# Performance work log

Measured on AMD Instinct MI355X. Metric: run time of the kernel, lower is better.

The kernel has to match this reference:

```python
"""Hybrid bidirectional encoder trunk: DEPTH layers of a single parallel-branch mixer sub-layer.

Each layer: h = RMSNorm(x); one combined input projection of h is partitioned into the
inputs of four token mixers (Fourier mixing, Conformer convolution module, mixture of
dilated sliding-window attentions with rotary, multi-scale centred pooling) plus one SiLU
gate path per mixer. Each mixer output is multiplied by its SiLU gate path, projected to
D_MODEL, weighted by a per-channel sigmoid merge gate computed from h, summed over mixers,
and passed through one output projection; plain residual add. A final RMSNorm follows.

Inputs: x (BATCH, SEQ, D_MODEL) float32 plus per-layer parameters stacked on a leading
DEPTH axis. Output: (BATCH, SEQ, D_MODEL).
"""
import jax, jax.numpy as jnp
from jax import lax

D_MODEL = 1024
BATCH = 8
SEQ = 4096
DEPTH = 2

N_BRANCH = 4
BRANCH_W = D_MODEL // 4
FOURIER_GROUPS = 4
FOURIER_GW = BRANCH_W // FOURIER_GROUPS
CONV_WIDTH = 31
CONV_PAD = CONV_WIDTH // 2
LN_EPS = 1e-5
HEAD_DIM = 64
HEADS_PER_GROUP = BRANCH_W // HEAD_DIM
DILATED_CFG = ((128, 1), (512, 4), (2048, 16))
N_ATT_GROUPS = len(DILATED_CFG)
ATT_QKV_W = N_ATT_GROUPS * HEADS_PER_GROUP * HEAD_DIM
ROPE_THETA = 10000.0
NEG_BIG = -1e30
POOL_SIZES = (2, 4, 8, 16)
POOL_GROUPS = len(POOL_SIZES)
POOL_GW = BRANCH_W // POOL_GROUPS
NORM_EPS = 1e-6

IN_A = BRANCH_W
IN_B = 2 * BRANCH_W
IN_C = 3 * ATT_QKV_W
IN_D = BRANCH_W
IN_VALUE = IN_A + IN_B + IN_C + IN_D
D_IN = IN_VALUE + N_BRANCH * BRANCH_W
SPLIT_POINTS = (IN_A, IN_A + IN_B, IN_A + IN_B + IN_C, IN_VALUE)


def rms_norm(x, g):
    xf = x.astype(jnp.float32)
    y = xf * lax.rsqrt(jnp.mean(xf * xf, axis=-1, keepdims=True) + NORM_EPS)
    return (y * g.astype(jnp.float32)).astype(x.dtype)


def layer_norm(x, g, b):
    xf = x.astype(jnp.float32)
    mu = jnp.mean(xf, axis=-1, keepdims=True)
    var = jnp.mean(jnp.square(xf - mu), axis=-1, keepdims=True)
    y = (xf - mu) * lax.rsqrt(var + LN_EPS)
    return (y * g.astype(jnp.float32) + b.astype(jnp.float32)).astype(x.dtype)


def rope_tables(seq):
    inv = 1.0 / (ROPE_THETA ** (jnp.arange(0, HEAD_DIM, 2, dtype=jnp.float32) / HEAD_DIM))
    ang = jnp.arange(seq, dtype=jnp.float32)[:, None] * inv[None, :]
    return jnp.cos(ang), jnp.sin(ang)


def apply_rope(t, cos, sin):
    half = t.shape[-1] // 2
    t1 = t[..., :half].astype(jnp.float32)
    t2 = t[..., half:].astype(jnp.float32)
    c = cos[None, :, None, :]
    s = sin[None, :, None, :]
    return jnp.concatenate([t1 * c - t2 * s, t2 * c + t1 * s], axis=-1).astype(t.dtype)


def fourier_mix(u, w_lin):
    B, S, _ = u.shape
    ug = u.astype(jnp.float32).reshape(B, S, FOURIER_GROUPS, FOURIER_GW)
    f = jnp.fft.fft2(ug, axes=(1, 3), norm="ortho").real
    f = f.astype(u.dtype).reshape(B, S, BRANCH_W)
    return f @ w_lin


def conformer_conv(u2, conv_w, conv_b, ln_g, ln_b, w_pw):
    a, g = jnp.split(u2, 2, axis=-1)
    u = a * jax.nn.sigmoid(g)
    y = lax.conv_general_dilated(
        u, conv_w.astype(u.dtype)[:, None, :], window_strides=(1,),
        padding=[(CONV_PAD, CONV_PAD)], dimension_numbers=("NWC", "WIO", "NWC"),
        feature_group_count=BRANCH_W) + conv_b
    y = jax.nn.silu(layer_norm(y, ln_g, ln_b))
    return y @ w_pw


def band_attention(q, k, v, half):
    N, L, H, dh = q.shape
    blk = half
    nb = -(-L // blk)
    Lp = nb * blk
    pad = Lp - L
    q = jnp.pad(q, ((0, 0), (0, pad), (0, 0), (0, 0)))
    k = jnp.pad(k, ((0, 0), (blk, pad + blk), (0, 0), (0, 0)))
    v = jnp.pad(v, ((0, 0), (blk, pad + blk), (0, 0), (0, 0)))
    qb = q.reshape(N, nb, blk, H, dh)
    kb = k.reshape(N, nb + 2, blk, H, dh)
    vb = v.reshape(N, nb + 2, blk, H, dh)
    kw = jnp.concatenate([kb[:, :-2], kb[:, 1:-1], kb[:, 2:]], axis=2)
    vw = jnp.concatenate([vb[:, :-2], vb[:, 1:-1], vb[:, 2:]], axis=2)
    s = jnp.einsum("nbqhd,nbkhd->nbhqk", qb, kw).astype(jnp.float32) * (HEAD_DIM ** -0.5)
    qi = jnp.arange(nb)[:, None, None] * blk + jnp.arange(blk)[None, :, None]
    kj = (jnp.arange(nb)[:, None, None] - 1) * blk + jnp.arange(3 * blk)[None, None, :]
    valid = (jnp.abs(qi - kj) <= half) & (kj >= 0) & (kj < L)
    s = jnp.where(valid[None, :, None], s, NEG_BIG)
    m = jnp.max(s, axis=-1, keepdims=True)
    p = jnp.exp(s - m)
    den = jnp.sum(p, axis=-1, keepdims=True)
    o = jnp.einsum("nbhqk,nbkhd->nbqhd", (p / den).astype(v.dtype), vw)
    lse = (m + jnp.log(den))[..., 0]
    o = o.reshape(N, Lp, H, dh)[:, :L]
    lse = lse.transpose(0, 1, 3, 2).reshape(N, Lp, H)[:, :L]
    return o, lse


def dilated_window_attention(q, k, v, dil, half):
    B, S, H, dh = q.shape
    L = S // dil

    def to_res(t):
        return t.reshape(B, L, dil, H, dh).transpose(0, 2, 1, 3, 4).reshape(B * dil, L, H, dh)

    o, lse = band_attention(to_res(q), to_res(k), to_res(v), half)
    o = o.reshape(B, dil, L, H, dh).transpose(0, 2, 1, 3, 4).reshape(B, S, H, dh)
    lse = lse.reshape(B, dil, L, H).transpose(0, 2, 1, 3).reshape(B, S, H)
    return o, lse


def dilated_mixture(qkv, cos, sin):
    B, S, _ = qkv.shape
    qkv = qkv.reshape(B, S, 3, N_ATT_GROUPS * HEADS_PER_GROUP, HEAD_DIM)
    q = apply_rope(qkv[:, :, 0], cos, sin).reshape(B, S, N_ATT_GROUPS, HEADS_PER_GROUP, HEAD_DIM)
    k = apply_rope(qkv[:, :, 1], cos, sin).reshape(B, S, N_ATT_GROUPS, HEADS_PER_GROUP, HEAD_DIM)
    v = qkv[:, :, 2].reshape(B, S, N_ATT_GROUPS, HEADS_PER_GROUP, HEAD_DIM)
    outs, lses = [], []
    for g, (window, dil) in enumerate(DILATED_CFG):
        o, l = dilated_window_attention(q[:, :, g], k[:, :, g], v[:, :, g], dil, window // (2 * dil))
        outs.append(o)
        lses.append(l)
    alpha = jax.nn.softmax(jnp.stack(lses, axis=0), axis=0)
    out = outs[0] * alpha[0][..., None].astype(outs[0].dtype)
    for g in range(1, N_ATT_GROUPS):
        out = out + outs[g] * alpha[g][..., None].astype(outs[g].dtype)
    return out.reshape(B, S, BRANCH_W)


def multiscale_pool(u, w_pool, pool_scale):
    B, S, _ = u.shape
    ug = u.astype(jnp.float32).reshape(B, S, POOL_GROUPS, POOL_GW)
    c = lax.cumsum(ug, axis=1)
    c = jnp.pad(c, ((0, 0), (1, 0), (0, 0), (0, 0)))
    pos = jnp.arange(S)
    outs = []
    for gi, size in enumerate(POOL_SIZES):
        lo = jnp.clip(pos - size // 2, 0, S - 1)
        hi = jnp.clip(pos + size - 1 - size // 2, 0, S - 1)
        cg = c[:, :, gi]
        win_sum = cg[:, hi + 1] - cg[:, lo]
        cnt = (hi - lo + 1).astype(jnp.float32)[None, :, None]
        outs.append(win_sum / cnt - ug[:, :, gi])
    pooled = jnp.stack(outs, axis=2).astype(u.dtype)
    y = jnp.einsum("bsgc,gcd->bsgd", pooled, w_pool).reshape(B, S, BRANCH_W)
    return y * pool_scale


def hybrid_layer(x, cos, sin, norm_g, w_in, w_fourier, conv_w, conv_b, conv_ln_g, conv_ln_b,
                 w_pw, w_pool, pool_scale, w_branch, w_gate, b_gate, w_out):
    B, S, _ = x.shape
    h = rms_norm(x, norm_g)
    z = h @ w_in
    u_a, u_b, u_c, u_d, u_gate = jnp.split(z, SPLIT_POINTS, axis=-1)
    gate_paths = jax.nn.silu(u_gate).reshape(B, S, N_BRANCH, BRANCH_W)
    branch_outs = (
        fourier_mix(u_a, w_fourier),
        conformer_conv(u_b, conv_w, conv_b, conv_ln_g, conv_ln_b, w_pw),
        dilated_mixture(u_c, cos, sin),
        multiscale_pool(u_d, w_pool, pool_scale),
    )
    merged = None
    for n, y in enumerate(branch_outs):
        y_n = (y * gate_paths[:, :, n]) @ w_branch[n]
        mg = jax.nn.sigmoid(h @ w_gate[n] + b_gate[n])
        merged = mg * y_n if merged is None else merged + mg * y_n
    return x + merged @ w_out


def setup_inputs(seed: int = 0) -> dict:
    key = jax.random.key(seed)
    ks = jax.random.split(key, 16)
    f32 = jnp.float32

    def nrm(k, shape, fan_in):
        return jax.random.normal(k, shape, f32) * (fan_in ** -0.5)

    return {
        "x": jax.random.normal(ks[0], (BATCH, SEQ, D_MODEL), f32),
        "norm_g": 1.0 + 0.05 * jax.random.normal(ks[1], (DEPTH, D_MODEL), f32),
        "w_in": nrm(ks[2], (DEPTH, D_MODEL, D_IN), D_MODEL),
        "w_fourier": nrm(ks[3], (DEPTH, BRANCH_W, BRANCH_W), BRANCH_W),
        "conv_w": nrm(ks[4], (DEPTH, CONV_WIDTH, BRANCH_W), CONV_WIDTH),
        "conv_b": 0.02 * jax.random.normal(ks[5], (DEPTH, BRANCH_W), f32),
        "conv_ln_g": 1.0 + 0.05 * jax.random.normal(ks[6], (DEPTH, BRANCH_W), f32),
        "conv_ln_b": 0.02 * jax.random.normal(ks[7], (DEPTH, BRANCH_W), f32),
        "w_pw": nrm(ks[8], (DEPTH, BRANCH_W, BRANCH_W), BRANCH_W),
        "w_pool": nrm(ks[9], (DEPTH, POOL_GROUPS, POOL_GW, POOL_GW), POOL_GW),
        "pool_scale": 1.0 + 0.1 * jax.random.normal(ks[10], (DEPTH, BRANCH_W), f32),
        "w_branch": nrm(ks[11], (DEPTH, N_BRANCH, BRANCH_W, D_MODEL), BRANCH_W),
        "w_gate": nrm(ks[12], (DEPTH, N_BRANCH, D_MODEL, D_MODEL), D_MODEL),
        "b_gate": 0.1 * jax.random.normal(ks[13], (DEPTH, N_BRANCH, D_MODEL), f32),
        "w_out": nrm(ks[14], (DEPTH, D_MODEL, D_MODEL), D_MODEL),
        "final_g": 1.0 + 0.05 * jax.random.normal(ks[15], (D_MODEL,), f32),
    }


def reference(x, norm_g, w_in, w_fourier, conv_w, conv_b, conv_ln_g, conv_ln_b, w_pw,
              w_pool, pool_scale, w_branch, w_gate, b_gate, w_out, final_g):
    cos, sin = rope_tables(x.shape[1])
    for l in range(DEPTH):
        x = hybrid_layer(x, cos, sin, norm_g[l], w_in[l], w_fourier[l], conv_w[l], conv_b[l],
                         conv_ln_g[l], conv_ln_b[l], w_pw[l], w_pool[l], pool_scale[l],
                         w_branch[l], w_gate[l], b_gate[l], w_out[l])
    return rms_norm(x, final_g)
```

## Files before the change

### kernel.hip

```cpp
#include <hip/hip_runtime.h>
#include <hip/hip_cooperative_groups.h>
#include <cstdio>
#include <cstdint>
namespace cg = cooperative_groups;

#ifndef ONE_LAUNCH
#define ONE_LAUNCH 1
#endif

typedef unsigned short bf16_t;
typedef short bf16x8 __attribute__((ext_vector_type(8)));
typedef float f32x4 __attribute__((ext_vector_type(4)));
typedef float f32x2 __attribute__((ext_vector_type(2)));
typedef unsigned u32x4 __attribute__((ext_vector_type(4)));
typedef unsigned u32x2 __attribute__((ext_vector_type(2)));

constexpr int NB = 8, SEQ = 4096, DM = 1024, MT = NB * SEQ, DIN = 4352, DEPTH = 2;
constexpr int ZA = 0, ZB = 256, ZQ = 768, ZK = 1536, ZV = 2304, ZD = 3072, ZG = 3328;
constexpr int NTHREADS = 512, NWAVES = 8;
constexpr int LDS_BYTES = 147456;

constexpr size_t WS_CTL = 0;
constexpr size_t WS_WIN = 65536;
constexpr size_t WS_WG = WS_WIN + (size_t)DEPTH * DIN * DM * 2;
constexpr size_t WS_WB = WS_WG + (size_t)DEPTH * 4096 * DM * 2;
constexpr size_t WS_WO = WS_WB + (size_t)DEPTH * 4 * 1024 * 256 * 2;
constexpr size_t WS_WF = WS_WO + (size_t)DEPTH * DM * DM * 2;
constexpr size_t WS_WPW = WS_WF + (size_t)DEPTH * 65536 * 2;
constexpr size_t WS_WPOOL = WS_WPW + (size_t)DEPTH * 65536 * 2;
constexpr size_t WS_TW = WS_WPOOL + (size_t)DEPTH * 4 * 4096 * 2;
constexpr size_t WS_RC = WS_TW + 4096 * 8;
constexpr size_t WS_RS = WS_RC + 4096 * 32 * 4;
constexpr size_t WS_RH = WS_RS + 4096 * 32 * 4;
constexpr size_t WS_H = WS_RH + 4096 * 64 * 2;
constexpr size_t WS_Z = WS_H + (size_t)MT * DM * 2;
constexpr size_t WS_P = WS_Z + (size_t)MT * DIN * 2;
constexpr size_t WS_FY = WS_P + (size_t)MT * DM * 2;
constexpr size_t WS_LSE = WS_FY + (size_t)NB * 4 * 64 * 64 * 64 * 4;
constexpr size_t WS_SS = WS_LSE + (size_t)3 * MT * 4 * 4;
constexpr size_t WS_AM = WS_SS + (size_t)DEPTH * MT * 4;
constexpr size_t WS_SH = WS_AM + (size_t)MT * 4;
constexpr size_t WS_SW = WS_SH + (size_t)MT * 4;
constexpr size_t WS_SWI = WS_SW + (size_t)DEPTH * 4096 * 4;
constexpr size_t WS_H8 = WS_SWI + (size_t)DEPTH * DIN * 4;
constexpr size_t WS_END = WS_H8 + (size_t)MT * DM;
constexpr size_t WS_FF = WS_CTL + 49152;
constexpr size_t WS_CNT = WS_CTL + 16384;

struct Args { const float* in[16]; float* out; unsigned char* ws; int ph_lo, ph_hi; };

__device__ __forceinline__ float bf2f(bf16_t v) { return __uint_as_float((unsigned)v << 16); }
__device__ __forceinline__ float bflo(unsigned w) { return __uint_as_float(w << 16); }
__device__ __forceinline__ float bfhi(unsigned w) { return __uint_as_float(w & 0xffff0000u); }
__device__ __forceinline__ bf16_t f2bf(float f) { unsigned u = __float_as_uint(f); u += 0x7fffu + ((u >> 16) & 1u); return (bf16_t)(u >> 16); }
typedef float f32x2n __attribute__((ext_vector_type(2)));
typedef __bf16 bf16x2n __attribute__((ext_vector_type(2)));
__device__ __forceinline__ unsigned pk2(float lo, float hi) { const f32x2n v = {lo, hi}; return __builtin_bit_cast(unsigned, __builtin_convertvector(v, bf16x2n)); }
__device__ __forceinline__ float sigmoidf_(float x) { return __builtin_amdgcn_rcpf(1.f + __builtin_amdgcn_exp2f(x * -1.44269504f)); }
__device__ __forceinline__ float siluf_(float x) { return x * sigmoidf_(x); }
__device__ __forceinline__ int opq(int v) { asm volatile("" : "+v"(v)); return v; }
#define TIDX opq((int)threadIdx.x)
__device__ __forceinline__ int opqs(int v) { asm volatile("" : "+s"(v)); return v; }
#define BIDX opqs((int)blockIdx.x)
__device__ __forceinline__ float row16_sum(float v) {
    v += __builtin_bit_cast(float, __builtin_amdgcn_update_dpp(0, __builtin_bit_cast(int, v), 0x128, 0xf, 0xf, false));
    v += __builtin_bit_cast(float, __builtin_amdgcn_update_dpp(0, __builtin_bit_cast(int, v), 0x124, 0xf, 0xf, false));
    v += __builtin_bit_cast(float, __builtin_amdgcn_update_dpp(0, __builtin_bit_cast(int, v), 0x122, 0xf, 0xf, false));
    v += __builtin_bit_cast(float, __builtin_amdgcn_update_dpp(0, __builtin_bit_cast(int, v), 0x121, 0xf, 0xf, false));
    return v;
}
__device__ __forceinline__ float wave_sum(float v) {
    v = row16_sum(v);
    const int vi = __builtin_bit_cast(int, v);
    return (__builtin_bit_cast(float, __builtin_amdgcn_readlane(vi, 0)) + __builtin_bit_cast(float, __builtin_amdgcn_readlane(vi, 16))) +
           (__builtin_bit_cast(float, __builtin_amdgcn_readlane(vi, 32)) + __builtin_bit_cast(float, __builtin_amdgcn_readlane(vi, 48)));
}


typedef float f32x16g __attribute__((ext_vector_type(16)));
typedef int i32x4 __attribute__((ext_vector_type(4)));
__device__ __forceinline__ f32x4 mfma16i8_g(bf16x8 a, bf16x8 b, f32x4 c) {
    i32x4 d = __builtin_amdgcn_mfma_i32_16x16x64_i8(__builtin_bit_cast(i32x4, a), __builtin_bit_cast(i32x4, b), __builtin_bit_cast(i32x4, c), 0, 0, 0);
    asm volatile("" :: "v"(a), "v"(b), "v"(d));
    return __builtin_bit_cast(f32x4, d);
}
__device__ __forceinline__ f32x4 mfma16_g(bf16x8 a, bf16x8 b, f32x4 c) {
    f32x4 d = __builtin_amdgcn_mfma_f32_16x16x32_bf16(a, b, c, 0, 0, 0);
    asm volatile("" :: "v"(a), "v"(b), "v"(d));
    return d;
}
__device__ __forceinline__ f32x16g mfma32_g(bf16x8 a, bf16x8 b, f32x16g c) {
    f32x16g d = __builtin_amdgcn_mfma_f32_32x32x16_bf16(a, b, c, 0, 0, 0);
    asm volatile("" :: "v"(a), "v"(b), "v"(d));
    return d;
}

struct Ctx {
    const float *x, *norm_g, *w_in, *w_fourier, *conv_w, *conv_b, *conv_ln_g, *conv_ln_b, *w_pw, *w_pool, *pool_scale, *w_branch, *w_gate, *b_gate, *w_out, *final_g;
    float* out;
    bf16_t *WinT, *WgT, *WbT, *WoT, *WfT, *WpwT, *WpoolT, *H, *Z, *P;
    float2* TW; float *RC, *RS, *LSE, *SS; unsigned* FY; unsigned* CNT; _Float16* RH; unsigned char* FF; unsigned* AM; float *SH, *SW; signed char *H8, *Wg8, *Win8; float* SWI;
};

constexpr int TR_WIN = (DM / 64) * (DIN / 64), TR_PER_LAYER = TR_WIN + 4 * 64 + 256 + 16 + 16 + 4;
struct TrItem { const float* W; bf16_t* WT; int K, N, kb, nb; };
__device__ __forceinline__ TrItem tr_decode(const Ctx& c, int G) {
    TrItem it; const int l = G / TR_PER_LAYER; int r = G % TR_PER_LAYER;
    if (r < TR_WIN) { it.W = c.w_in + (size_t)l * DM * DIN; it.WT = c.WinT + (size_t)l * DIN * DM; it.K = DM; it.N = DIN; }
    else { r -= TR_WIN;
        {
            if (r < 256) { const int n = r >> 6; r &= 63; it.W = c.w_branch + (size_t)(l * 4 + n) * 256 * DM; it.WT = c.WbT + (size_t)(l * 4 + n) * 1024 * 256; it.K = 256; it.N = DM; }
            else { r -= 256;
                if (r < 256) { it.W = c.w_out + (size_t)l * DM * DM; it.WT = c.WoT + (size_t)l * DM * DM; it.K = DM; it.N = DM; }
                else { r -= 256;
                    if (r < 16) { it.W = c.w_fourier + (size_t)l * 65536; it.WT = c.WfT + (size_t)l * 65536; it.K = 256; it.N = 256; }
                    else { r -= 16;
                        if (r < 16) { it.W = c.w_pw + (size_t)l * 65536; it.WT = c.WpwT + (size_t)l * 65536; it.K = 256; it.N = 256; }
                        else { r -= 16; it.W = c.w_pool + (size_t)(l * 4 + r) * 4096; it.WT = c.WpoolT + (size_t)(l * 4 + r) * 4096; it.K = 64; it.N = 64; r = 0; } } } } } }
    const int nnb = it.N / 64; it.kb = r / nnb; it.nb = r % nnb; return it;
}
__device__ __forceinline__ void convert_i8_strip(const float* W, int ldw, signed char* WT, float* SWp, float* scr) {
    const int t = TIDX, kg = t >> 6, nn = t & 63;
    float am = 0.f;
#pragma unroll 1
    for (int i0 = 0; i0 < 128; i0 += 64) {
        float v[64];
#pragma unroll
        for (int i = 0; i < 64; ++i) v[i] = W[(size_t)(kg + 8 * (i0 + i)) * ldw + nn];
#pragma unroll
        for (int i = 0; i < 64; ++i) am = fmaxf(am, fabsf(v[i]));
    }
    scr[kg * 64 + nn] = am;
    __syncthreads();
    if (t < 64) { float m = scr[t];
#pragma unroll
        for (int k = 1; k < 8; ++k) m = fmaxf(m, scr[k * 64 + t]);
        scr[512 + t] = m; SWp[t] = m * (1.f / 127.f); }
    __syncthreads();
    const float cm = scr[512 + nn], inv = cm > 0.f ? 127.f / cm : 0.f;
    __syncthreads();
    float r[8];
#pragma unroll
    for (int i = 0; i < 8; ++i) r[i] = W[(size_t)(kg + 8 * i) * ldw + nn];
#pragma unroll 1
    for (int kb = 0; kb < 16; ++kb) {
#pragma unroll
        for (int i = 0; i < 8; ++i) scr[1024 + (kg + 8 * i) * 65 + nn] = r[i] * inv + 12582912.0f;
        __syncthreads();
        if (kb + 1 < 16) {
#pragma unroll
            for (int i = 0; i < 8; ++i) r[i] = W[(size_t)((kb + 1) * 64 + kg + 8 * i) * ldw + nn]; }
        { const int on = t >> 3, kc = t & 7;
          const unsigned* sp = (const unsigned*)(scr + 1024 + (8 * kc) * 65 + on);
          u32x2 o; o.x = (sp[0] & 0xffu) | ((sp[65] & 0xffu) << 8) | ((sp[2 * 65] & 0xffu) << 16) | (sp[3 * 65] << 24);
          o.y = (sp[4 * 65] & 0xffu) | ((sp[5 * 65] & 0xffu) << 8) | ((sp[6 * 65] & 0xffu) << 16) | (sp[7 * 65] << 24);
          *(u32x2*)(WT + (size_t)on * DM + kb * 64 + 8 * kc) = o; }
        __syncthreads();
    }
}
__device__ __forceinline__ void convert_strip(const Ctx& c, float* scr, int l, int s) {
    if (s < 64) { const int n = s >> 4, cs = (s & 15) * 64;
        convert_i8_strip(c.w_gate + (size_t)(l * 4 + n) * DM * DM + cs, DM, c.Wg8 + ((size_t)l * 4096 + n * 1024 + cs) * DM, c.SW + (size_t)l * 4096 + n * 1024 + cs, scr); }
    else { const int cs = (s - 64) * 64;
        convert_i8_strip(c.w_in + (size_t)l * DM * DIN + cs, DIN, c.Win8 + ((size_t)l * DIN + cs) * DM, c.SWI + (size_t)l * DIN + cs, scr); }
}
__device__ __forceinline__ void convert_items(const Ctx& c, float* scr, int g_lo, int g_hi, int first, int stride) {
    const int t = TIDX, kk0 = t >> 6, nn = t & 63;
    int G = g_lo + first;
    if (G >= g_hi) return;
    float r[8];
    TrItem it = tr_decode(c, G);
#pragma unroll
    for (int i = 0; i < 8; ++i) r[i] = it.W[(size_t)(it.kb * 64 + kk0 + 8 * i) * it.N + it.nb * 64 + nn];
    for (;;) {
#pragma unroll
        for (int i = 0; i < 8; ++i) scr[(kk0 + 8 * i) * 65 + nn] = r[i];
        __syncthreads();
        const int Gn = G + stride; const bool more = Gn < g_hi;
        TrItem nx = it;
        if (more) { nx = tr_decode(c, Gn);
#pragma unroll
            for (int i = 0; i < 8; ++i) r[i] = nx.W[(size_t)(nx.kb * 64 + kk0 + 8 * i) * nx.N + nx.nb * 64 + nn]; }
        { const int on = t >> 3, kc = t & 7;
          const float* sp = scr + (8 * kc) * 65 + on;
          u32x4 o; o.x = pk2(sp[0], sp[65]); o.y = pk2(sp[2 * 65], sp[3 * 65]); o.z = pk2(sp[4 * 65], sp[5 * 65]); o.w = pk2(sp[6 * 65], sp[7 * 65]);
          *(u32x4*)(it.WT + (size_t)(it.nb * 64 + on) * it.K + it.kb * 64 + 8 * kc) = o; }
        __syncthreads();
        if (!more) break;
        it = nx; G = Gn;
    }
}
__device__ __forceinline__ void phase_pre(const Ctx& c, float* lds) {
    for (int s_ = BIDX; s_ < DIN / 64; s_ += gridDim.x) convert_strip(c, lds, 0, 64 + s_);
    const int gt = BIDX * NTHREADS + TIDX, NT = gridDim.x * NTHREADS;
    for (int i = gt; i < DEPTH * MT; i += NT) c.SS[i] = 0.f;
    for (int i = gt; i < MT; i += NT) c.AM[i] = 0u;
    if (gt < 4) ((unsigned*)c.FF)[gt] = 0xffffffffu;
    for (int i = gt; i < DEPTH * 128 * 16; i += NT) c.CNT[i] = 0u;
    for (int i = gt; i < 4096; i += NT) { float s, co; sincospif((float)i / 2048.f, &s, &co); c.TW[i] = make_float2(co, s); }
    for (int i = gt; i < 4096 * 32; i += NT) {
        const int pos = i >> 5, k = i & 31;
        const float inv = exp2f(-(float)k * (13.287712379549449f / 32.0f));
        double tq = (double)pos * (double)inv * 0.3183098861837907;
        tq -= 2.0 * rint(tq * 0.5);
        float s, co; sincospif((float)tq, &s, &co);
        c.RH[pos * 64 + k] = (_Float16)co; c.RH[pos * 64 + 32 + k] = (_Float16)s;
    }
}

__device__ __forceinline__ float row16_max(float v) {
    v = fmaxf(v, __builtin_bit_cast(float, __builtin_amdgcn_update_dpp(0, __builtin_bit_cast(int, v), 0x128, 0xf, 0xf, false)));
    v = fmaxf(v, __builtin_bit_cast(float, __builtin_amdgcn_update_dpp(0, __builtin_bit_cast(int, v), 0x124, 0xf, 0xf, false)));
    v = fmaxf(v, __builtin_bit_cast(float, __builtin_amdgcn_update_dpp(0, __builtin_bit_cast(int, v), 0x122, 0xf, 0xf, false)));
    v = fmaxf(v, __builtin_bit_cast(float, __builtin_amdgcn_update_dpp(0, __builtin_bit_cast(int, v), 0x121, 0xf, 0xf, false)));
    return v;
}
__device__ __forceinline__ float wave_max(float v) {
    v = row16_max(v);
    const int vi = __builtin_bit_cast(int, v);
    return fmaxf(fmaxf(__builtin_bit_cast(float, __builtin_amdgcn_readlane(vi, 0)), __builtin_bit_cast(float, __builtin_amdgcn_readlane(vi, 16))),
                 fmaxf(__builtin_bit_cast(float, __builtin_amdgcn_readlane(vi, 32)), __builtin_bit_cast(float, __builtin_amdgcn_readlane(vi, 48))));
}
__device__ __forceinline__ unsigned q8x4(f32x4 y, float inv) {
    const f32x4 m = y * inv + 12582912.0f;
    return (__float_as_uint(m[0]) & 0xffu) | ((__float_as_uint(m[1]) & 0xffu) << 8) | ((__float_as_uint(m[2]) & 0xffu) << 16) | (__float_as_uint(m[3]) << 24);
}
__device__ __forceinline__ void phase_norm_bf16(const float* xin, const float* g, bf16_t* H, signed char* H8, float* SH) {
    const int tid_ = TIDX; const int lane = tid_ & 63, wave = tid_ >> 6;
    const int gw = BIDX * NWAVES + wave, NGW = gridDim.x * NWAVES;
    f32x4 gv[4];
#pragma unroll
    for (int j = 0; j < 4; ++j) gv[j] = *(const f32x4*)(g + 4 * (lane + 64 * j));
    for (int m = gw; m < MT; m += 2 * NGW) {
        const int m2 = (m + NGW < MT) ? m + NGW : m;
        const f32x4* xr = (const f32x4*)(xin + (size_t)m * DM); const f32x4* xr2 = (const f32x4*)(xin + (size_t)m2 * DM);
        f32x4 v[4], w[4]; float s = 0.f, s2 = 0.f;
#pragma unroll
        for (int j = 0; j < 4; ++j) { v[j] = xr[lane + 64 * j]; w[j] = xr2[lane + 64 * j]; }
#pragma unroll
        for (int j = 0; j < 4; ++j) { s += v[j].x * v[j].x + v[j].y * v[j].y + v[j].z * v[j].z + v[j].w * v[j].w; s2 += w[j].x * w[j].x + w[j].y * w[j].y + w[j].z * w[j].z + w[j].w * w[j].w; }
        const float rstd = 1.0f / sqrtf(wave_sum(s) * (1.f / DM) + 1e-6f), rstd2 = 1.0f / sqrtf(wave_sum(s2) * (1.f / DM) + 1e-6f);
        float a1 = 0.f, a2 = 0.f;
#pragma unroll
        for (int j = 0; j < 4; ++j) { v[j] = v[j] * rstd * gv[j]; w[j] = w[j] * rstd2 * gv[j];
            a1 = fmaxf(a1, fmaxf(fmaxf(fabsf(v[j].x), fabsf(v[j].y)), fmaxf(fabsf(v[j].z), fabsf(v[j].w)))); a2 = fmaxf(a2, fmaxf(fmaxf(fabsf(w[j].x), fabsf(w[j].y)), fmaxf(fabsf(w[j].z), fabsf(w[j].w)))); }
        a1 = wave_max(a1); a2 = wave_max(a2);
        const float i1 = a1 > 0.f ? 127.f / a1 : 0.f, i2 = a2 > 0.f ? 127.f / a2 : 0.f;
        unsigned* q = (unsigned*)(H8 + (size_t)m * DM); unsigned* q2 = (unsigned*)(H8 + (size_t)m2 * DM);
#pragma unroll
        for (int j = 0; j < 4; ++j) q[lane + 64 * j] = q8x4(v[j], i1);
#pragma unroll
        for (int j = 0; j < 4; ++j) q2[lane + 64 * j] = q8x4(w[j], i2);
        if (lane == 0) { SH[m] = a1 * (1.f / 127.f); SH[m2] = a2 * (1.f / 127.f); }
    }
}
__device__ __forceinline__ void phase_norm_final(float* xio, const float* g) {
    const int tid_ = TIDX; const int lane = tid_ & 63, wave = tid_ >> 6;
    const int gw = BIDX * NWAVES + wave, NGW = gridDim.x * NWAVES;
    f32x4 gv[4];
#pragma unroll
    for (int j = 0; j < 4; ++j) gv[j] = *(const f32x4*)(g + 4 * (lane + 64 * j));
    for (int m = gw; m < MT; m += NGW) {
        f32x4* xr = (f32x4*)(xio + (size_t)m * DM);
        f32x4 v[4]; float s = 0.f;
#pragma unroll
        for (int j = 0; j < 4; ++j) { v[j] = xr[lane + 64 * j]; s += v[j].x * v[j].x + v[j].y * v[j].y + v[j].z * v[j].z + v[j].w * v[j].w; }
        const float rstd = 1.0f / sqrtf(wave_sum(s) * (1.f / DM) + 1e-6f);
#pragma unroll
        for (int j = 0; j < 4; ++j) xr[lane + 64 * j] = v[j] * rstd * gv[j];
    }
}

typedef float f32x16 __attribute__((ext_vector_type(16)));
typedef _Float16 h16x8 __attribute__((ext_vector_type(8)));
#define LASP __attribute__((address_space(3)))
__device__ __forceinline__ unsigned cvtpk(float lo, float hi) { return pk2(lo, hi); }
struct AttnU { int b, g, hI, d, L, r, hh, i0; };
__device__ __forceinline__ AttnU attn_decode(int u) {
    AttnU a; a.b = u / 192; const int rem = u % 192; a.g = rem >> 6; const int rem2 = rem & 63; a.hI = rem2 >> 4; const int rqb = rem2 & 15;
    a.d = 1 << (2 * a.g); a.L = SEQ / a.d; const int nqb = a.L / 256; a.r = rqb / nqb; a.hh = a.g * 4 + a.hI; a.i0 = (rqb % nqb) * 256; return a;
}
__device__ __forceinline__ void attn_phase_mfma(const Ctx& c, unsigned char* lds_raw, bool do_store) {
    LASP unsigned char* Kt = (LASP unsigned char*)lds_raw;
    LASP unsigned* Vt = (LASP unsigned*)(lds_raw + 49152);
    const int t = TIDX, lane = t & 63, wave = __builtin_amdgcn_readfirstlane(t >> 6), rq = lane & 31, h = lane >> 5;
    constexpr int NAT = NB * 192;
    const int G = gridDim.x;
    int u = BIDX;
    if (u >= NAT) return;
    u32x4 ka[3], kb2[3], va[3], vb[3], qn[4];
    h16x8 tq[4], tkc[3], tks[3];
#define ATT_PREFETCH(uu_) do { const AttnU A_ = attn_decode(uu_); \
        { const bf16_t* qr_ = c.Z + ((size_t)A_.b * SEQ + A_.r + A_.d * (A_.i0 + 32 * wave + rq)) * DIN + ZQ + A_.hh * 64 + 8 * h; \
          qn[0] = *(const u32x4*)qr_; qn[1] = *(const u32x4*)(qr_ + 16); qn[2] = *(const u32x4*)(qr_ + 32); qn[3] = *(const u32x4*)(qr_ + 48); } \
        _Pragma("unroll") for (int i = 0; i < 3; ++i) { \
            { const int id = t + 512 * i, row = id >> 2, dc = id & 3, j = A_.i0 - 64 + row; \
              ka[i] = (u32x4){0u, 0u, 0u, 0u}; kb2[i] = ka[i]; \
              if (j >= 0 && j < A_.L) { const int pos = A_.r + A_.d * j; const bf16_t* kr = c.Z + ((size_t)A_.b * SEQ + pos) * DIN + ZK + A_.hh * 64 + 8 * dc; \
                  ka[i] = *(const u32x4*)kr; kb2[i] = *(const u32x4*)(kr + 32); } } \
            { const int id = t + 512 * i, rp = id % 192, dc8 = id / 192, j0 = A_.i0 - 64 + 2 * rp; \
              va[i] = (u32x4){0u, 0u, 0u, 0u}; vb[i] = va[i]; \
              if (j0 >= 0 && j0 < A_.L) va[i] = *(const u32x4*)(c.Z + ((size_t)A_.b * SEQ + A_.r + A_.d * j0) * DIN + ZV + A_.hh * 64 + 8 * dc8); \
              if (j0 + 1 >= 0 && j0 + 1 < A_.L) vb[i] = *(const u32x4*)(c.Z + ((size_t)A_.b * SEQ + A_.r + A_.d * (j0 + 1)) * DIN + ZV + A_.hh * 64 + 8 * dc8); } } } while (0)
#define ATT_TABLES(uu_) do { const AttnU A_ = attn_decode(uu_); \
        { const _Float16* rh_ = c.RH + (A_.r + A_.d * (A_.i0 + 32 * wave + rq)) * 64 + 8 * h; \
          tq[0] = *(const h16x8*)rh_; tq[1] = *(const h16x8*)(rh_ + 16); tq[2] = *(const h16x8*)(rh_ + 32); tq[3] = *(const h16x8*)(rh_ + 48); } \
        _Pragma("unroll") for (int i = 0; i < 3; ++i) { const int id = t + 512 * i, row = id >> 2, dc = id & 3; \
            int posk = A_.r + A_.d * (A_.i0 - 64 + row); posk = posk < 0 ? 0 : (posk > SEQ - 1 ? SEQ - 1 : posk);         \
            tkc[i] = *(const h16x8*)(c.RH + posk * 64 + 8 * dc); tks[i] = *(const h16x8*)(c.RH + posk * 64 + 32 + 8 * dc); } } while (0)
    ATT_PREFETCH(u);
    for (;;) {
        ATT_TABLES(u);
        asm volatile("" ::: "memory");
        const AttnU A = attn_decode(u);
        const int b = A.b, g = A.g, hI = A.hI, d = A.d, L = A.L, r = A.r, hh = A.hh, i0 = A.i0;
        const int iq = i0 + 32 * wave + rq, posq = r + d * iq;
        const size_t tokq = (size_t)b * SEQ + posq;
        bf16_t* qrow = c.Z + tokq * DIN + ZQ + hh * 64;
        bf16x8 qf[4];
        {
            const u32x4 q0 = qn[0], q1 = qn[1], q2 = qn[2], q3 = qn[3];
            const h16x8 cav = tq[0], cbv = tq[1], sav = tq[2], sbv = tq[3];
            const float sc = 0.125f * 1.44269504f;
            u32x4 o0, o1, o2, o3;
    #pragma unroll
            for (int e = 0; e < 4; ++e) {
                const float ca_0 = (float)cav[2 * e], ca_1 = (float)cav[2 * e + 1], sa_0 = (float)sav[2 * e], sa_1 = (float)sav[2 * e + 1];
                const float cb_0 = (float)cbv[2 * e], cb_1 = (float)cbv[2 * e + 1], sb_0 = (float)sbv[2 * e], sb_1 = (float)sbv[2 * e + 1];
                const float a0 = bflo(q0[e]), a1 = bfhi(q0[e]), b0 = bflo(q2[e]), b1 = bfhi(q2[e]);
                const float e0 = bflo(q1[e]), e1 = bfhi(q1[e]), f0 = bflo(q3[e]), f1 = bfhi(q3[e]);
                o0[e] = pk2((a0 * ca_0 - b0 * sa_0) * sc, (a1 * ca_1 - b1 * sa_1) * sc);
                o2[e] = pk2((b0 * ca_0 + a0 * sa_0) * sc, (b1 * ca_1 + a1 * sa_1) * sc);
                o1[e] = pk2((e0 * cb_0 - f0 * sb_0) * sc, (e1 * cb_1 - f1 * sb_1) * sc);
                o3[e] = pk2((f0 * cb_0 + e0 * sb_0) * sc, (f1 * cb_1 + e1 * sb_1) * sc);
            }
            qf[0] = __builtin_bit_cast(bf16x8, o0); qf[1] = __builtin_bit_cast(bf16x8, o1); qf[2] = __builtin_bit_cast(bf16x8, o2); qf[3] = __builtin_bit_cast(bf16x8, o3);
        }
#pragma unroll
        for (int i = 0; i < 3; ++i) {
            const int id = t + 512 * i, row = id >> 2, dc = id & 3;
            const h16x8 kcv = tkc[i], ksv = tks[i];
            u32x4 olo, ohi;
#pragma unroll
            for (int e = 0; e < 4; ++e) {
                const float l0 = bflo(ka[i][e]), l1 = bfhi(ka[i][e]), h0 = bflo(kb2[i][e]), h1 = bfhi(kb2[i][e]);
                const float cc0 = (float)kcv[2 * e], cc1 = (float)kcv[2 * e + 1], ss0 = (float)ksv[2 * e], ss1 = (float)ksv[2 * e + 1];
                olo[e] = pk2(l0 * cc0 - h0 * ss0, l1 * cc1 - h1 * ss1);
                ohi[e] = pk2(h0 * cc0 + l0 * ss0, h1 * cc1 + l1 * ss1);
            }
            *(LASP u32x4*)(Kt + row * 128 + ((dc ^ (row & 7)) << 4)) = olo;
            *(LASP u32x4*)(Kt + row * 128 + (((4 + dc) ^ (row & 7)) << 4)) = ohi;
            const int rp = id % 192, dc8 = id / 192;
#pragma unroll
            for (int e = 0; e < 4; ++e) {
                Vt[(8 * dc8 + 2 * e) * 194 + rp] = (va[i][e] & 0xffffu) | (vb[i][e] << 16);
                Vt[(8 * dc8 + 2 * e + 1) * 194 + rp] = (va[i][e] >> 16) | (vb[i][e] & 0xffff0000u);
            }
        }
        __syncthreads();
        const int un = u + G;
        if (un < NAT) ATT_PREFETCH(un);
        asm volatile("" ::: "memory");
        f32x16 sacc[5];
    #pragma unroll
        for (int kb = 0; kb < 5; ++kb)
    #pragma unroll
            for (int e = 0; e < 16; ++e) sacc[kb][e] = 0.f;
    #pragma unroll
        for (int s4 = 0; s4 < 4; ++s4) {
    #pragma unroll
            for (int kb = 0; kb < 5; ++kb) {
                const int row = 32 * wave + 32 * kb + rq;
                const bf16x8 kf = *(const LASP bf16x8*)(Kt + row * 128 + (((2 * s4 + h) ^ (row & 7)) << 4));
                sacc[kb] = mfma32_g(kf, qf[s4], sacc[kb]);
            }
            __builtin_amdgcn_sched_barrier(0);
        }
        asm volatile("s_nop 15\n\ts_nop 15" : "+v"(sacc[0]), "+v"(sacc[1]), "+v"(sacc[2]), "+v"(sacc[3]), "+v"(sacc[4]));
        const int jbase = i0 - 64 + 32 * wave;
        float mx = -1e30f;
    #pragma unroll
        for (int kb = 0; kb < 5; ++kb)
    #pragma unroll
            for (int e = 0; e < 16; ++e) {
                const int row = (e & 3) + 8 * (e >> 2) + 4 * h, rel = 32 * kb + row - rq, j = jbase + 32 * kb + row;
                const bool valid = (rel >= 0) && (rel <= 128) && (j >= 0) && (j < L);
                const float sv = valid ? sacc[kb][e] : -1e30f;
                sacc[kb][e] = sv; mx = fmaxf(mx, sv);
            }
        mx = fmaxf(mx, __shfl_xor(mx, 32));
        float lsum = 0.f;
    #pragma unroll
        for (int kb = 0; kb < 5; ++kb)
    #pragma unroll
            for (int e = 0; e < 16; ++e) { const float p = __builtin_amdgcn_exp2f(sacc[kb][e] - mx); sacc[kb][e] = p; lsum += p; }
        lsum += __shfl_xor(lsum, 32);
        f32x16 oacc[2];
    #pragma unroll
        for (int db = 0; db < 2; ++db)
    #pragma unroll
            for (int e = 0; e < 16; ++e) oacc[db][e] = 0.f;
    #pragma unroll
        for (int kb = 0; kb < 5; ++kb)
    #pragma unroll
            for (int s2 = 0; s2 < 2; ++s2) {
                u32x4 pw;
    #pragma unroll
                for (int e = 0; e < 4; ++e) pw[e] = cvtpk(sacc[kb][8 * s2 + 2 * e], sacc[kb][8 * s2 + 2 * e + 1]);
                const bf16x8 pf = __builtin_bit_cast(bf16x8, pw);
                const int kp = (32 * wave + 32 * kb + 16 * s2 + 4 * h) >> 1;
    #pragma unroll
                for (int db = 0; db < 2; ++db) {
                    const LASP unsigned* vp = Vt + (32 * db + rq) * 194 + kp;
                    const u32x2 g0 = *(const LASP u32x2*)vp, g1 = *(const LASP u32x2*)(vp + 4);
                    const u32x4 aw = (u32x4){g0.x, g0.y, g1.x, g1.y};
                    oacc[db] = mfma32_g(__builtin_bit_cast(bf16x8, aw), pf, oacc[db]);
                }
            }
        asm volatile("s_nop 15\n\ts_nop 15" : "+v"(oacc[0]), "+v"(oacc[1]));
        if (do_store) {
            const float inv = 1.f / lsum;
    #pragma unroll
            for (int db = 0; db < 2; ++db)
    #pragma unroll
                for (int g4 = 0; g4 < 4; ++g4) {
                    const u32x2 w = (u32x2){cvtpk(oacc[db][4 * g4] * inv, oacc[db][4 * g4 + 1] * inv), cvtpk(oacc[db][4 * g4 + 2] * inv, oacc[db][4 * g4 + 3] * inv)};
                    *(u32x2*)(qrow + 32 * db + 8 * g4 + 4 * h) = w;
                }
            if (h == 0) c.LSE[((size_t)g * MT + tokq) * 4 + hI] = mx * 0.69314718f + __logf(lsum);
        }
        __syncthreads();
        if (un >= NAT) break;
        u = un;
    }
#undef ATT_PREFETCH
#undef ATT_TABLES
}

__device__ __forceinline__ f32x4 mfma16(bf16x8 a, bf16x8 b, f32x4 c) { return mfma16_g(a, b, c); }
template <int KSTEPS, int UNR = 2>
__device__ __forceinline__ void gemm64(const LASP unsigned char* Y, int kbyte0, const bf16_t* Bt, int ldb, f32x4 (&acc)[4][2], int fr, int fq) {
#pragma unroll UNR
    for (int ks = 0; ks < KSTEPS; ++ks) {
        bf16x8 bfr[2], afr[4];
#pragma unroll
        for (int n = 0; n < 2; ++n) bfr[n] = *(const bf16x8*)(Bt + (size_t)(16 * n + fr) * ldb + ks * 32 + 8 * fq);
#pragma unroll
        for (int m = 0; m < 4; ++m) afr[m] = *(const LASP bf16x8*)(Y + (16 * m + fr) * 528 + kbyte0 + (ks * 32 + 8 * fq) * 2);
#pragma unroll
        for (int m = 0; m < 4; ++m)
#pragma unroll
            for (int n = 0; n < 2; ++n) acc[m][n] = mfma16(bfr[n], afr[m], acc[m][n]);
        __builtin_amdgcn_sched_barrier(0);
    }
}
__device__ __forceinline__ bf16x8 pack8(f32x4 lo, f32x4 hi) {
    u32x4 w; w.x = cvtpk(lo[0], lo[1]); w.y = cvtpk(lo[2], lo[3]); w.z = cvtpk(hi[0], hi[1]); w.w = cvtpk(hi[2], hi[3]);
    return __builtin_bit_cast(bf16x8, w);
}
__device__ __forceinline__ bf16x8 dft_frag(int rowidx, int kbase, int fq, bool perm, int which  ) {
    float v[8];
#pragma unroll
    for (int j = 0; j < 8; ++j) {
        const int k = kbase + (perm ? (16 * (j >> 2) + 4 * fq + (j & 3)) : (8 * fq + j));
        float sn, cs; sincospif((float)((rowidx * k) & 63) * (1.f / 32.f), &sn, &cs);
        v[j] = which == 0 ? cs : (which == 1 ? sn : -sn);
    }
    u32x4 w; w.x = pk2(v[0], v[1]); w.y = pk2(v[2], v[3]); w.z = pk2(v[4], v[5]); w.w = pk2(v[6], v[7]);
    return __builtin_bit_cast(bf16x8, w);
}

__device__ __forceinline__ void fft1_phase_wave(const Ctx& c, unsigned char* lds_raw) {
    LASP unsigned char* TB = (LASP unsigned char*)lds_raw;
    LASP unsigned char* TA = (LASP unsigned char*)(lds_raw + 16384);
    const int t = TIDX, lane = t & 63, wave = __builtin_amdgcn_readfirstlane(t >> 6), fr = lane & 15, fq = lane >> 4;
#pragma unroll 1
    for (int i = 0; i < 5; ++i) {
        const int ft = wave * 5 + i;
        if (ft < 16) { const int ks = ft >> 3, n = (ft >> 1) & 3, which = ft & 1;
            *(LASP bf16x8*)(TB + (ft * 64 + lane) * 16) = dft_frag(16 * n + fr, 32 * ks, fq, false, which); }
        else { const int f2 = ft - 16, mb = f2 / 6, r6 = f2 % 6, ks = r6 / 3, which = r6 % 3;
            *(LASP bf16x8*)(TA + (f2 * 64 + lane) * 16) = dft_frag(16 * mb + fr, 32 * ks, fq, true, which); }
    }
    __syncthreads();
#define FT_B(ks_, n_, w_) (*(const LASP bf16x8*)(TB + ((((ks_) * 4 + (n_)) * 2 + (w_)) * 64 + lane) * 16))
#define FT_A(mb_, ks_, w_) (*(const LASP bf16x8*)(TA + ((((mb_) * 2 + (ks_)) * 3 + (w_)) * 64 + lane) * 16))
    const int nunits = NB * 4 * 64;
    for (int u = (int)BIDX * 8 + wave; u < nunits; u += (int)gridDim.x * 8) {
        const int s2 = u & 63, bg = u >> 6, g = bg & 3, b = bg >> 2;
        bf16x8 ua[4][2];
#pragma unroll
        for (int m = 0; m < 4; ++m)
#pragma unroll
            for (int ks = 0; ks < 2; ++ks) ua[m][ks] = *(const bf16x8*)(c.Z + (size_t)(b * SEQ + 64 * (16 * m + fr) + s2) * DIN + ZA + 64 * g + 32 * ks + 8 * fq);
        float2 twv[2][2];
#pragma unroll
        for (int mp = 0; mp < 2; ++mp)
#pragma unroll
            for (int q = 0; q < 2; ++q) twv[mp][q] = c.TW[((16 * (2 * mp + q) + fr) * s2) & 4095];
#pragma unroll 1
        for (int n = 0; n < 4; ++n) {
            f32x4 wre[4], wim[4];
#pragma unroll
            for (int m = 0; m < 4; ++m) { wre[m] = (f32x4){0.f, 0.f, 0.f, 0.f}; wim[m] = wre[m]; }
#pragma unroll
            for (int ks = 0; ks < 2; ++ks) {
                const bf16x8 cb = FT_B(ks, n, 0), sb = FT_B(ks, n, 1);
#pragma unroll
                for (int m = 0; m < 4; ++m) { wre[m] = mfma16(ua[m][ks], cb, wre[m]); wim[m] = mfma16(ua[m][ks], sb, wim[m]); }
                __builtin_amdgcn_sched_barrier(0);
            }
            asm volatile("s_nop 15\n\ts_nop 15" : "+v"(wre[0]), "+v"(wre[1]), "+v"(wre[2]), "+v"(wre[3]), "+v"(wim[0]), "+v"(wim[1]), "+v"(wim[2]), "+v"(wim[3]));
            bf16x8 bre[2], bim[2];
#pragma unroll
            for (int ks = 0; ks < 2; ++ks) { bre[ks] = pack8(wre[2 * ks], wre[2 * ks + 1]); bim[ks] = pack8(wim[2 * ks], wim[2 * ks + 1]); }
            asm volatile("s_nop 7" : "+v"(bre[0]), "+v"(bre[1]), "+v"(bim[0]), "+v"(bim[1]));
#pragma unroll
            for (int mp = 0; mp < 2; ++mp) {
                f32x4 yre[2], yin[2];
#pragma unroll
                for (int q = 0; q < 2; ++q) { yre[q] = (f32x4){0.f, 0.f, 0.f, 0.f}; yin[q] = yre[q]; }
#pragma unroll
                for (int ks = 0; ks < 2; ++ks) {
#pragma unroll
                    for (int q = 0; q < 2; ++q) { const bf16x8 ca = FT_A(2 * mp + q, ks, 0); yre[q] = mfma16(bre[ks], ca, yre[q]); yin[q] = mfma16(bim[ks], ca, yin[q]); }
                    __builtin_amdgcn_sched_barrier(0);
#pragma unroll
                    for (int q = 0; q < 2; ++q) { yre[q] = mfma16(bim[ks], FT_A(2 * mp + q, ks, 2), yre[q]); yin[q] = mfma16(bre[ks], FT_A(2 * mp + q, ks, 1), yin[q]); }
                    __builtin_amdgcn_sched_barrier(0);
                }
                asm volatile("s_nop 15\n\ts_nop 15" : "+v"(yre[0]), "+v"(yin[0]), "+v"(yre[1]), "+v"(yin[1]));
#pragma unroll
                for (int q = 0; q < 2; ++q) {
                    const int k1 = 16 * (2 * mp + q) + fr;
                    const float2 tw = twv[mp][q];
                    u32x4 wv;
#pragma unroll
                    for (int rg = 0; rg < 4; ++rg) { const float yr = yre[q][rg], yi = -yin[q][rg]; wv[rg] = pk2(yr * tw.x + yi * tw.y, yi * tw.x - yr * tw.y); }
                    *(u32x4*)(c.FY + ((size_t)(bg * 64 + k1) * 64 + s2) * 64 + 16 * n + 4 * fq) = wv;
                }
            }
        }
    }
#undef FT_A
#undef FT_B
    __syncthreads();
}

template <int KSTEPS>
__device__ __forceinline__ void gemm64_ldb(const bf16_t* Bt, int ldb, bf16x8 (&bfr)[KSTEPS][2], int fr, int fq) {
#pragma unroll
    for (int ks = 0; ks < KSTEPS; ++ks)
#pragma unroll
        for (int n = 0; n < 2; ++n) bfr[ks][n] = *(const bf16x8*)(Bt + (size_t)(16 * n + fr) * ldb + ks * 32 + 8 * fq);
}
template <int KSTEPS>
__device__ __forceinline__ void gemm64_pre(const LASP unsigned char* Y, int kbyte0, const bf16x8 (&bfr)[KSTEPS][2], f32x4 (&acc)[4][2], int fr, int fq) {
#pragma unroll
    for (int ks = 0; ks < KSTEPS; ++ks) {
        bf16x8 afr[4];
#pragma unroll
        for (int m = 0; m < 4; ++m) afr[m] = *(const LASP bf16x8*)(Y + (16 * m + fr) * 528 + kbyte0 + (ks * 32 + 8 * fq) * 2);
#pragma unroll
        for (int m = 0; m < 4; ++m)
#pragma unroll
            for (int n = 0; n < 2; ++n) acc[m][n] = mfma16(bfr[ks][n], afr[m], acc[m][n]);
        __builtin_amdgcn_sched_barrier(0);
    }
}
__device__ __forceinline__ void fft2_phase_mfma(const Ctx& c, int l, unsigned char* lds_raw) {
    LASP unsigned char* F = (LASP unsigned char*)lds_raw;
    const int t = TIDX, lane = t & 63, wave = __builtin_amdgcn_readfirstlane(t >> 6), fr = lane & 15, fq = lane >> 4, g = wave >> 1, nh = wave & 1;
    bf16x8 cF[4][2], sF[4][2];
#pragma unroll
    for (int m = 0; m < 4; ++m)
#pragma unroll
        for (int ks = 0; ks < 2; ++ks) { cF[m][ks] = dft_frag(16 * m + fr, 32 * ks, fq, false, 0); sF[m][ks] = dft_frag(16 * m + fr, 32 * ks, fq, false, 1); }
    bf16x8 bwf[8][2];
    gemm64_ldb<8>(c.WfT + (size_t)l * 65536 + (size_t)(32 * wave) * 256, 256, bwf, fr, fq);
    for (int u = BIDX; u < NB * 64; u += gridDim.x) {
        const int b = u >> 6, k1 = u & 63;
        const unsigned* src = c.FY + (size_t)((b * 4 + g) * 64 + k1) * 4096;
        u32x2 gpq[4][2];
#pragma unroll
        for (int m = 0; m < 4; ++m)
#pragma unroll
            for (int n = 0; n < 2; ++n) gpq[m][n] = *(const u32x2*)(c.Z + ((size_t)b * SEQ + k1 + 64 * (16 * m + fr)) * DIN + ZG + 32 * wave + 16 * n + 4 * fq);
#pragma unroll
        for (int nn = 0; nn < 2; ++nn) {
            const int cp = 16 * (2 * nh + nn) + fr;
            bf16x8 bre[2], bim[2];
#pragma unroll
            for (int ks = 0; ks < 2; ++ks) {
                unsigned w[8];
#pragma unroll
                for (int j = 0; j < 8; ++j) w[j] = src[(32 * ks + 8 * fq + j) * 64 + cp];
                u32x4 re, im;
#pragma unroll
                for (int e = 0; e < 4; ++e) { re[e] = (w[2 * e] & 0xffffu) | (w[2 * e + 1] << 16); im[e] = (w[2 * e] >> 16) | (w[2 * e + 1] & 0xffff0000u); }
                bre[ks] = __builtin_bit_cast(bf16x8, re); bim[ks] = __builtin_bit_cast(bf16x8, im);
            }
            f32x4 dacc[4];
#pragma unroll
            for (int m = 0; m < 4; ++m) dacc[m] = (f32x4){0.f, 0.f, 0.f, 0.f};
#pragma unroll
            for (int ks = 0; ks < 2; ++ks) {
#pragma unroll
                for (int m = 0; m < 4; ++m) dacc[m] = mfma16(bre[ks], cF[m][ks], dacc[m]);
                __builtin_amdgcn_sched_barrier(0);
#pragma unroll
                for (int m = 0; m < 4; ++m) dacc[m] = mfma16(bim[ks], sF[m][ks], dacc[m]);
                __builtin_amdgcn_sched_barrier(0);
            }
            asm volatile("s_nop 15" : "+v"(dacc[0]), "+v"(dacc[1]), "+v"(dacc[2]), "+v"(dacc[3]));
#pragma unroll
            for (int m = 0; m < 4; ++m) {
                u32x2 wv; wv.x = cvtpk(dacc[m][0] * (1.f / 512.f), dacc[m][1] * (1.f / 512.f)); wv.y = cvtpk(dacc[m][2] * (1.f / 512.f), dacc[m][3] * (1.f / 512.f));
                *(LASP u32x2*)(F + (16 * m + fr) * 528 + (g * 64 + 16 * (2 * nh + nn) + 4 * fq) * 2) = wv;
            }
        }
        __syncthreads();
        f32x4 acc[4][2];
#pragma unroll
        for (int m = 0; m < 4; ++m)
#pragma unroll
            for (int n = 0; n < 2; ++n) acc[m][n] = (f32x4){0.f, 0.f, 0.f, 0.f};
        gemm64_pre<8>(F, 0, bwf, acc, fr, fq);
#pragma unroll
        for (int m = 0; m < 4; ++m)
#pragma unroll
            for (int n = 0; n < 2; ++n) {
                const size_t tok = (size_t)b * SEQ + k1 + 64 * (16 * m + fr); const int col = 32 * wave + 16 * n + 4 * fq;
                const u32x2 gp = gpq[m][n];
                u32x2 o; o.x = cvtpk(acc[m][n][0] * siluf_(bflo(gp.x)), acc[m][n][1] * siluf_(bfhi(gp.x))); o.y = cvtpk(acc[m][n][2] * siluf_(bflo(gp.y)), acc[m][n][3] * siluf_(bfhi(gp.y)));
                *(u32x2*)(c.P + tok * DM + col) = o;
            }
        __syncthreads();
    }
}

__device__ __forceinline__ void tok_unit_mfma(const Ctx& c, int l, int u, unsigned char* lds_raw) {
    LASP float* A = (LASP float*)lds_raw;
    LASP unsigned char* Y = (LASP unsigned char*)(lds_raw + 96256);
    const int t = TIDX, lane = t & 63, wave = __builtin_amdgcn_readfirstlane(t >> 6), ch = t & 255, half = t >> 8, fr = lane & 15, fq = lane >> 4;
    const int b = u >> 6, s0 = (u & 63) * 64, tok0 = b * SEQ + s0;
    u32x4 ga[6], gg[6];
#pragma unroll
    for (int i = 0; i < 6; ++i) {
        const int id = t + 512 * i, row = id >> 5, c8 = (id & 31) * 8, sp = s0 - 15 + row;
        ga[i] = (u32x4){0u, 0u, 0u, 0u}; gg[i] = ga[i];
        if (id < 94 * 32 && sp >= 0 && sp < SEQ) { const bf16_t* zr = c.Z + (size_t)(b * SEQ + sp) * DIN + ZB + c8; ga[i] = *(const u32x4*)zr; gg[i] = *(const u32x4*)(zr + 256); }
    }
    const int cp2 = 2 * (t & 127), tg16 = (t >> 7) * 16;
    f32x2 cw[31];
#pragma unroll
    for (int w = 0; w < 31; ++w) cw[w] = *(const f32x2*)(c.conv_w + (size_t)l * 31 * 256 + w * 256 + cp2);
    const f32x2 cb = *(const f32x2*)(c.conv_b + l * 256 + cp2);
    u32x4 pr[5];
#pragma unroll
    for (int i = 0; i < 5; ++i) {
        const int id = t + 512 * i, row = id >> 5, c8 = (id & 31) * 8, sp = s0 - 8 + row;
        pr[i] = (u32x4){0u, 0u, 0u, 0u};
        if (id < 79 * 32 && sp >= 0 && sp < SEQ) pr[i] = *(const u32x4*)(c.Z + (size_t)(b * SEQ + sp) * DIN + ZD + c8);
    }
    asm volatile("" ::: "memory");
#pragma unroll
    for (int i = 0; i < 6; ++i) {
        const int id = t + 512 * i;
        if (id < 94 * 32) {
            const int row = id >> 5, c8 = (id & 31) * 8;
            const u32x4 a = ga[i], g4 = gg[i];
            f32x4 v0, v1;
            v0[0] = bflo(a.x) * sigmoidf_(bflo(g4.x)); v0[1] = bfhi(a.x) * sigmoidf_(bfhi(g4.x)); v0[2] = bflo(a.y) * sigmoidf_(bflo(g4.y)); v0[3] = bfhi(a.y) * sigmoidf_(bfhi(g4.y));
            v1[0] = bflo(a.z) * sigmoidf_(bflo(g4.z)); v1[1] = bfhi(a.z) * sigmoidf_(bfhi(g4.z)); v1[2] = bflo(a.w) * sigmoidf_(bflo(g4.w)); v1[3] = bfhi(a.w) * sigmoidf_(bfhi(g4.w));
            *(LASP f32x4*)(A + row * 256 + c8) = v0; *(LASP f32x4*)(A + row * 256 + c8 + 4) = v1;
        }
    }
    __syncthreads();
    f32x2 y[16];
#pragma unroll
    for (int cc = 0; cc < 2; ++cc) {
        f32x2 rows[38];
#pragma unroll
        for (int r = 0; r < 38; ++r) rows[r] = *(const LASP f32x2*)(A + (tg16 + cc * 8 + r) * 256 + cp2);
#pragma unroll
        for (int i = 0; i < 8; ++i) {
            f32x2 acc = cb;
#pragma unroll
            for (int w = 0; w < 31; ++w) acc = __builtin_elementwise_fma(rows[i + w], cw[w], acc);
            y[cc * 8 + i] = acc;
        }
        __builtin_amdgcn_sched_barrier(0);
    }
    bf16x8 bw[8][2];
    gemm64_ldb<8>(c.WpwT + (size_t)l * 65536 + (size_t)(32 * wave) * 256, 256, bw, fr, fq);
    u32x2 gp1[4][2];
#pragma unroll
    for (int m = 0; m < 4; ++m)
#pragma unroll
        for (int n = 0; n < 2; ++n) gp1[m][n] = *(const u32x2*)(c.Z + ((size_t)tok0 + 16 * m + fr) * DIN + ZG + 256 + 32 * wave + 16 * n + 4 * fq);
    __syncthreads();
#pragma unroll
    for (int i = 0; i < 16; ++i) *(LASP f32x2*)(A + (tg16 + i) * 256 + cp2) = y[i];
    __syncthreads();
    {
        const int seg = lane >> 4, sl = lane & 15;
        f32x4 lg[4], lb[4];
#pragma unroll
        for (int j = 0; j < 4; ++j) { lg[j] = *(const f32x4*)(c.conv_ln_g + l * 256 + 64 * j + 4 * sl); lb[j] = *(const f32x4*)(c.conv_ln_b + l * 256 + 64 * j + 4 * sl); }
#pragma unroll
        for (int it = 0; it < 2; ++it) {
            const int tk = wave * 8 + it * 4 + seg;
            f32x4 xv[4];
#pragma unroll
            for (int j = 0; j < 4; ++j) xv[j] = *(const LASP f32x4*)(A + tk * 256 + 64 * j + 4 * sl);
            const f32x4 s4 = (xv[0] + xv[1]) + (xv[2] + xv[3]);
            const float mean = row16_sum((s4[0] + s4[1]) + (s4[2] + s4[3])) * (1.f / 256.f);
#pragma unroll
            for (int j = 0; j < 4; ++j) xv[j] = xv[j] - mean;
            const f32x4 q4 = (xv[0] * xv[0] + xv[1] * xv[1]) + (xv[2] * xv[2] + xv[3] * xv[3]);
            const float rstd = __builtin_amdgcn_rsqf(row16_sum((q4[0] + q4[1]) + (q4[2] + q4[3])) * (1.f / 256.f) + 1e-5f);
#pragma unroll
            for (int j = 0; j < 4; ++j) {
                const f32x4 yv = xv[j] * rstd * lg[j] + lb[j];
                u32x2 o; o.x = cvtpk(siluf_(yv[0]), siluf_(yv[1])); o.y = cvtpk(siluf_(yv[2]), siluf_(yv[3]));
                *(LASP u32x2*)(Y + tk * 528 + (64 * j + 4 * sl) * 2) = o;
            }
        }
    }
    __syncthreads();
#pragma unroll
    for (int i = 0; i < 5; ++i) {
        const int id = t + 512 * i;
        if (id < 79 * 32) {
            const int row = id >> 5, c8 = (id & 31) * 8; const u32x4 a = pr[i];
            f32x4 v0, v1;
            v0[0] = bflo(a.x); v0[1] = bfhi(a.x); v0[2] = bflo(a.y); v0[3] = bfhi(a.y); v1[0] = bflo(a.z); v1[1] = bfhi(a.z); v1[2] = bflo(a.w); v1[3] = bfhi(a.w);
            *(LASP f32x4*)(A + row * 256 + c8) = v0; *(LASP f32x4*)(A + row * 256 + c8 + 4) = v1;
        }
    }
    const int pgi = wave >> 1, pcb = (wave & 1) * 32;
    bf16x8 pw[2][2];
    gemm64_ldb<2>(c.WpoolT + (size_t)(l * 4 + pgi) * 4096 + (size_t)pcb * 64, 64, pw, fr, fq);
    u32x2 gp3[4][2]; f32x4 psc[2];
#pragma unroll
    for (int n = 0; n < 2; ++n) {
        psc[n] = *(const f32x4*)(c.pool_scale + l * 256 + pgi * 64 + pcb + 16 * n + 4 * fq);
#pragma unroll
        for (int m = 0; m < 4; ++m) gp3[m][n] = *(const u32x2*)(c.Z + ((size_t)tok0 + 16 * m + fr) * DIN + ZG + 768 + pgi * 64 + pcb + 16 * n + 4 * fq);
    }
    {
        f32x4 acc[4][2];
#pragma unroll
        for (int m = 0; m < 4; ++m)
#pragma unroll
            for (int n = 0; n < 2; ++n) acc[m][n] = (f32x4){0.f, 0.f, 0.f, 0.f};
        gemm64_pre<8>(Y, 0, bw, acc, fr, fq);
#pragma unroll
        for (int m = 0; m < 4; ++m)
#pragma unroll
            for (int n = 0; n < 2; ++n) {
                const size_t tok = (size_t)tok0 + 16 * m + fr; const int col = 32 * wave + 16 * n + 4 * fq;
                const u32x2 gp = gp1[m][n];
                u32x2 o; o.x = cvtpk(acc[m][n][0] * siluf_(bflo(gp.x)), acc[m][n][1] * siluf_(bfhi(gp.x))); o.y = cvtpk(acc[m][n][2] * siluf_(bflo(gp.y)), acc[m][n][3] * siluf_(bfhi(gp.y)));
                *(u32x2*)(c.P + tok * DM + 256 + col) = o;
            }
    }
    __syncthreads();
    {
        const int gi = ch >> 6, sz = 2 << gi;
        float xr[47];
#pragma unroll
        for (int r = 0; r < 47; ++r) xr[r] = A[(half * 32 + r) * 256 + ch];
        float w2c[47], w4c[47], w8c[47];
#pragma unroll
        for (int r = 1; r < 47; ++r) w2c[r] = xr[r - 1] + xr[r];
#pragma unroll
        for (int r = 2; r < 46; ++r) w4c[r] = w2c[r - 1] + w2c[r + 1];
#pragma unroll
        for (int r = 4; r < 44; ++r) w8c[r] = w4c[r - 2] + w4c[r + 2];
        if (s0 == 0 || s0 == SEQ - 64) {
#pragma unroll
            for (int i = 0; i < 32; ++i) {
                const int r = i + 8, tk = half * 32 + i, sp = s0 + tk;
                const float w16 = w8c[r - 4] + w8c[r + 4];
                const float wsum = gi == 0 ? w2c[r] : (gi == 1 ? w4c[r] : (gi == 2 ? w8c[r] : w16));
                int lo = sp - sz / 2; if (lo < 0) lo = 0;
                int hi = sp + sz - 1 - sz / 2; if (hi > SEQ - 1) hi = SEQ - 1;
                *(LASP bf16_t*)(Y + tk * 528 + ch * 2) = f2bf(wsum * __builtin_amdgcn_rcpf((float)(hi - lo + 1)) - xr[r]);
            }
        } else {
            const float invsz = __uint_as_float((unsigned)(126 - gi) << 23);
#pragma unroll
            for (int i = 0; i < 32; ++i) {
                const int r = i + 8, tk = half * 32 + i;
                const float w16 = w8c[r - 4] + w8c[r + 4];
                const float wsum = gi == 0 ? w2c[r] : (gi == 1 ? w4c[r] : (gi == 2 ? w8c[r] : w16));
                *(LASP bf16_t*)(Y + tk * 528 + ch * 2) = f2bf(wsum * invsz - xr[r]);
            }
        }
    }
    __syncthreads();
    {
        f32x4 acc[4][2];
#pragma unroll
        for (int m = 0; m < 4; ++m)
#pragma unroll
            for (int n = 0; n < 2; ++n) acc[m][n] = (f32x4){0.f, 0.f, 0.f, 0.f};
        gemm64_pre<2>(Y, pgi * 128, pw, acc, fr, fq);
#pragma unroll
        for (int m = 0; m < 4; ++m)
#pragma unroll
            for (int n = 0; n < 2; ++n) {
                const size_t tok = (size_t)tok0 + 16 * m + fr; const int col = pgi * 64 + pcb + 16 * n + 4 * fq;
                const u32x2 gp = gp3[m][n]; const f32x4 ps = psc[n];
                u32x2 o; o.x = cvtpk(acc[m][n][0] * ps[0] * siluf_(bflo(gp.x)), acc[m][n][1] * ps[1] * siluf_(bfhi(gp.x))); o.y = cvtpk(acc[m][n][2] * ps[2] * siluf_(bflo(gp.y)), acc[m][n][3] * ps[3] * siluf_(bfhi(gp.y)));
                *(u32x2*)(c.P + tok * DM + 768 + col) = o;
            }
    }
    __syncthreads();
}

__device__ __forceinline__ void phase_combine(const Ctx& c) {
    const int gt = BIDX * NTHREADS + TIDX, NT = gridDim.x * NTHREADS;
    for (int idx = gt; idx < MT * 32; idx += NT) {
        const size_t m = idx >> 5; const int c8 = (idx & 31) * 8, hI = c8 >> 6;
        const float l0 = c.LSE[((size_t)0 * MT + m) * 4 + hI], l1 = c.LSE[((size_t)1 * MT + m) * 4 + hI], l2 = c.LSE[((size_t)2 * MT + m) * 4 + hI];
        const float mx = fmaxf(l0, fmaxf(l1, l2));
        const float e0 = __expf(l0 - mx), e1 = __expf(l1 - mx), e2 = __expf(l2 - mx), inv = __builtin_amdgcn_rcpf(e0 + e1 + e2);
        const float a0 = e0 * inv, a1 = e1 * inv, a2 = e2 * inv;
        const bf16_t* zr = c.Z + m * DIN;
        const u32x4 o0 = *(const u32x4*)(zr + ZQ + (0 * 4 + hI) * 64 + (c8 & 63));
        const u32x4 o1 = *(const u32x4*)(zr + ZQ + (1 * 4 + hI) * 64 + (c8 & 63));
        const u32x4 o2 = *(const u32x4*)(zr + ZQ + (2 * 4 + hI) * 64 + (c8 & 63));
        const u32x4 gp = *(const u32x4*)(zr + ZG + 512 + c8);
        u32x4 res;
#pragma unroll
        for (int q = 0; q < 4; ++q) {
            const float vlo = (a0 * bflo(o0[q]) + a1 * bflo(o1[q]) + a2 * bflo(o2[q])) * siluf_(bflo(gp[q]));
            const float vhi = (a0 * bfhi(o0[q]) + a1 * bfhi(o1[q]) + a2 * bfhi(o2[q])) * siluf_(bfhi(gp[q]));
            res[q] = pk2(vlo, vhi);
        }
        *(u32x4*)(c.P + m * DM + 512 + c8) = res;
    }
}

namespace pg8 {
#define PG8_LAS __attribute__((address_space(3)))
typedef unsigned short bf16_t;
typedef short bf16x8 __attribute__((ext_vector_type(8)));
typedef float f32x4 __attribute__((ext_vector_type(4)));
typedef unsigned u32x4 __attribute__((ext_vector_type(4)));
constexpr int BM = 256, BK = 64, HALF = 128, HTB = HALF * BK * 2  , STAGE_BYTES = 8 * HTB, NXCD = 8, WGM = 8;

__host__ __device__ __forceinline__ int lds_byte(int r, int c) { const int st = (r >> 4) * 2 + (c >> 5), rr = r & 15, cc = c & 31, ob = rr * 64 + cc * 2; return st * 1024 + (ob ^ (((ob >> 9) & 1) << 5)); }
__host__ __device__ __forceinline__ void stage_rc(int b, int& R, int& C) { const int st = b / 1024, sb = b % 1024, swz = sb ^ (((sb >> 9) & 1) << 5); R = (st >> 1) * 16 + swz / 64; C = (st & 1) * 32 + (swz % 64) / 2; }
__host__ __device__ __forceinline__ int perm32(int rho) { const int n = rho >> 4, i = rho & 15; return 8 * (i >> 2) + 4 * n + (i & 3); }

struct Unit { int pm, pn, sub; };
template <int LDA_, int LDB_, int K_, int ASUB_, int BSUB_, bool I8_ = false> struct GemmT { const bf16_t* A; const bf16_t* Bt; static constexpr int lda = LDA_, ldb = LDB_, K = K_; static constexpr size_t a_sub = ASUB_, b_sub = BSUB_; static constexpr bool i8 = I8_; };

struct StaticOrder {
    int nM, nN, nwg, G, c;
    __host__ __device__ void init(int M, int N, int G_, int c_) { nM = M / BM; nN = N / BM; nwg = nM * nN; G = G_; c = c_; }
    __host__ __device__ bool next(int i, Unit& u) const {
        const long L = (long)i * G + c; if (L >= nwg) return false;
        int wgid = (int)L; { const int q = nwg / NXCD, r = nwg % NXCD, xcd = wgid % NXCD, off = wgid / NXCD; wgid = (xcd < r ? xcd * (q + 1) : r * (q + 1) + (xcd - r) * q) + off; }
        const int nig = WGM * nN, gid = wgid / nig, fm = gid * WGM, gsz = (nM - fm) < WGM ? (nM - fm) : WGM;
        u.pm = fm + ((wgid % nig) % gsz); u.pn = (wgid % nig) / gsz; u.sub = 0; return true;
    }
    __device__ __forceinline__ void a_ready(const Unit&) const {}
    __device__ __forceinline__ void done(const Unit&) const {}
};


__device__ __forceinline__ unsigned cvt_pk_bf16(float lo, float hi) { return ::pk2(lo, hi); }
template <int ACT  > struct EpiBf16 {
    static constexpr bool PERM = true, AFTER_DRAIN = false; static_assert(ACT == 0 || ACT == 2, "EpiBf16: ACT is 0 (none) or 2 (sigmoid)");
    bf16_t* O; int ldc; const float* bias; int split_cols; size_t split_stride; float scale0;
    __device__ __forceinline__ void operator()(const f32x4 (&acc)[2][2][4][2], const Unit& u, int wr, int wc, int fr, int fq) const {
        asm volatile("" : "+v"(fr), "+v"(fq));
        const int row0 = u.pm * BM + wr * 64 + fr; int colt = u.pn * BM; bf16_t* base = O;
        float sc = 1.f; if (split_cols) { const int t = colt / split_cols; base += (size_t)t * split_stride; colt -= t * split_cols; if (t == 0) sc = scale0; }
        const int col0 = colt + wc * 32 + 8 * fq, bcol0 = u.pn * BM + wc * 32 + 8 * fq;
        f32x4 bv[2][2];
#pragma unroll
        for (int bj = 0; bj < 2; ++bj)
#pragma unroll
            for (int n = 0; n < 2; ++n) bv[bj][n] = bias ? *(const f32x4*)(bias + bcol0 + bj * HALF + 4 * n) : (f32x4){0.f, 0.f, 0.f, 0.f};
#pragma unroll
        for (int ai = 0; ai < 2; ++ai)
#pragma unroll
            for (int m = 0; m < 4; ++m) { bf16_t* rowp = base + (size_t)(row0 + ai * HALF + m * 16) * ldc + col0;
#pragma unroll
                for (int bj = 0; bj < 2; ++bj) { f32x4 v0 = acc[ai][bj][m][0] + bv[bj][0], v1 = acc[ai][bj][m][1] + bv[bj][1];
                    if (ACT == 2) {
#pragma unroll
                        for (int q = 0; q < 4; ++q) { v0[q] = __builtin_amdgcn_rcpf(1.0f + __builtin_amdgcn_exp2f(v0[q] * -1.44269504f)); v1[q] = __builtin_amdgcn_rcpf(1.0f + __builtin_amdgcn_exp2f(v1[q] * -1.44269504f)); } }
                    v0 = v0 * sc; v1 = v1 * sc; u32x4 w; w.x = cvt_pk_bf16(v0[0], v0[1]); w.y = cvt_pk_bf16(v0[2], v0[3]); w.z = cvt_pk_bf16(v1[0], v1[1]); w.w = cvt_pk_bf16(v1[2], v1[3]);
                    *(u32x4*)(rowp + bj * HALF) = w; } }
    }
};


struct EpiZI8 {
    static constexpr bool PERM = true, AFTER_DRAIN = false;
    bf16_t* O; int ldc; const float* SH; const float* SW;
    __device__ __forceinline__ void operator()(const f32x4 (&acc)[2][2][4][2], const Unit& u, int wr, int wc, int fr, int fq) const {
        asm volatile("" : "+v"(fr), "+v"(fq));
        const int row0 = u.pm * BM + wr * 64 + fr, col0 = u.pn * BM + wc * 32 + 8 * fq;
        f32x4 wv[2][2];
#pragma unroll
        for (int bj = 0; bj < 2; ++bj)
#pragma unroll
            for (int n = 0; n < 2; ++n) wv[bj][n] = *(const f32x4*)(SW + col0 + bj * HALF + 4 * n);
#pragma unroll
        for (int ai = 0; ai < 2; ++ai)
#pragma unroll
            for (int m = 0; m < 4; ++m) { bf16_t* rowp = O + (size_t)(row0 + ai * HALF + m * 16) * ldc + col0;
                const float rs = SH[row0 + ai * HALF + m * 16];
#pragma unroll
                for (int bj = 0; bj < 2; ++bj) {
                    const f32x4 v0 = (__builtin_convertvector(__builtin_bit_cast(i32x4, acc[ai][bj][m][0]), f32x4) * wv[bj][0]) * rs, v1 = (__builtin_convertvector(__builtin_bit_cast(i32x4, acc[ai][bj][m][1]), f32x4) * wv[bj][1]) * rs;
                    u32x4 w; w.x = cvt_pk_bf16(v0[0], v0[1]); w.y = cvt_pk_bf16(v0[2], v0[3]); w.z = cvt_pk_bf16(v1[0], v1[1]); w.w = cvt_pk_bf16(v1[2], v1[3]);
                    *(u32x4*)(rowp + bj * HALF) = w; } }
    }
};
struct EpiGateU8 {
    static constexpr bool PERM = true, AFTER_DRAIN = false; static constexpr int BPERM = 2;
    unsigned char* O; const float* bias; const float* SH; const float* SW;
    __device__ __forceinline__ void operator()(const f32x4 (&acc)[2][2][4][2], const Unit& u, int wr, int wc, int fr, int fq) const {
        asm volatile("" : "+v"(fr), "+v"(fq));
        const int row0 = u.pm * BM + wr * 64 + fr, col0 = u.pn * BM + wc * 64 + 16 * fq;
        const int gn = u.pn >> 2, gbase = (gn < 3) ? 3072 + 1024 * gn : 0;
        f32x4 bv[2][2];
#pragma unroll
        for (int bj = 0; bj < 2; ++bj)
#pragma unroll
            for (int n = 0; n < 2; ++n) bv[bj][n] = *(const f32x4*)(bias + col0 + 8 * bj + 4 * n) * -1.44269504f;
        f32x4 wv[2][2];
#pragma unroll
        for (int bj = 0; bj < 2; ++bj)
#pragma unroll
            for (int n = 0; n < 2; ++n) wv[bj][n] = *(const f32x4*)(SW + col0 + 8 * bj + 4 * n) * -1.44269504f;
        float rsv[8];
#pragma unroll
        for (int i = 0; i < 8; ++i) rsv[i] = SH[row0 + (i >> 2) * HALF + (i & 3) * 16];
#define EPG_Q4(dst_, a_, w_, rs_, b_) do { const f32x4 x_ = (__builtin_convertvector(__builtin_bit_cast(i32x4, a_), f32x4) * (w_)) * (rs_) + (b_); f32x4 e_; e_[0] = __builtin_amdgcn_exp2f(x_[0]); e_[1] = __builtin_amdgcn_exp2f(x_[1]); e_[2] = __builtin_amdgcn_exp2f(x_[2]); e_[3] = __builtin_amdgcn_exp2f(x_[3]); \
            e_ = e_ + 1.0f; f32x4 r_; r_[0] = __builtin_amdgcn_rcpf(e_[0]); r_[1] = __builtin_amdgcn_rcpf(e_[1]); r_[2] = __builtin_amdgcn_rcpf(e_[2]); r_[3] = __builtin_amdgcn_rcpf(e_[3]); \
            r_ = r_ * 255.0f + 8388608.0f; \
            const unsigned t01_ = __builtin_amdgcn_perm(__float_as_uint(fmaxf(r_[1], 8388609.0f)), __float_as_uint(fmaxf(r_[0], 8388609.0f)), 0x0c0c0400u), t23_ = __builtin_amdgcn_perm(__float_as_uint(fmaxf(r_[3], 8388609.0f)), __float_as_uint(fmaxf(r_[2], 8388609.0f)), 0x0c0c0400u); \
            dst_ = t01_ | (t23_ << 16); } while (0)
#pragma unroll
        for (int ai = 0; ai < 2; ++ai)
#pragma unroll
            for (int m = 0; m < 4; ++m) { unsigned char* rowp = O + (size_t)(row0 + ai * HALF + m * 16) * 8704 + gbase + (col0 & 1023);
                const float rs = rsv[ai * 4 + m];
                u32x4 w; EPG_Q4(w.x, acc[ai][0][m][0], wv[0][0], rs, bv[0][0]); EPG_Q4(w.y, acc[ai][0][m][1], wv[0][1], rs, bv[0][1]);
                EPG_Q4(w.z, acc[ai][1][m][0], wv[1][0], rs, bv[1][0]); EPG_Q4(w.w, acc[ai][1][m][1], wv[1][1], rs, bv[1][1]);
                *(u32x4*)rowp = w; }
#undef EPG_Q4
    }
};
struct EpiMerge {
    static constexpr bool PERM = true, AFTER_DRAIN = false;
    const unsigned char* MG; bf16_t* O;
    __device__ __forceinline__ void operator()(const f32x4 (&acc)[2][2][4][2], const Unit& u, int wr, int wc, int fr, int fq) const {
        asm volatile("" : "+v"(fr), "+v"(fq));
        const int row0 = u.pm * BM + wr * 64 + fr, col0 = u.pn * BM + wc * 32 + 8 * fq;
        const bool rmw = (u.sub != 0);
        constexpr int DEPTH = 8;
        u32x2 gq[16]; u32x4 pq[16];
#define EPM_ROW(i) ((size_t)(row0 + ((i) >> 3) * HALF + (((i) >> 1) & 3) * 16))
#define EPM_LOAD(i) do { const size_t row_ = EPM_ROW(i); const int cb_ = col0 + ((i) & 1) * HALF; gq[i] = *(const u32x2*)(MG + row_ * 8704 + ((u.sub < 3) ? 3072 + 1024 * u.sub : 0) + cb_); \
        if (rmw) pq[i] = *(const u32x4*)(O + row_ * 1024 + cb_); } while (0)
#pragma unroll
        for (int i = 0; i < DEPTH; ++i) EPM_LOAD(i);
        asm volatile("" ::: "memory");
#pragma unroll
        for (int i = 0; i < 16; ++i) {
            const int ai = i >> 3, m = (i >> 1) & 3, bj = i & 1;
            const u32x2 g = gq[i];
            f32x4 v0 = acc[ai][bj][m][0] * (1.0f / 255.0f), v1 = acc[ai][bj][m][1] * (1.0f / 255.0f);
            v0[0] *= (float)(g.x & 0xffu); v0[1] *= (float)((g.x >> 8) & 0xffu); v0[2] *= (float)((g.x >> 16) & 0xffu); v0[3] *= (float)(g.x >> 24);
            v1[0] *= (float)(g.y & 0xffu); v1[1] *= (float)((g.y >> 8) & 0xffu); v1[2] *= (float)((g.y >> 16) & 0xffu); v1[3] *= (float)(g.y >> 24);
            if (rmw) { const u32x4 p = pq[i];
                v0[0] += __uint_as_float(p.x << 16); v0[1] += __uint_as_float(p.x & 0xffff0000u); v0[2] += __uint_as_float(p.y << 16); v0[3] += __uint_as_float(p.y & 0xffff0000u);
                v1[0] += __uint_as_float(p.z << 16); v1[1] += __uint_as_float(p.z & 0xffff0000u); v1[2] += __uint_as_float(p.w << 16); v1[3] += __uint_as_float(p.w & 0xffff0000u); }
            u32x4 w; w.x = cvt_pk_bf16(v0[0], v0[1]); w.y = cvt_pk_bf16(v0[2], v0[3]); w.z = cvt_pk_bf16(v1[0], v1[1]); w.w = cvt_pk_bf16(v1[2], v1[3]);
            *(u32x4*)(O + EPM_ROW(i) * 1024 + col0 + bj * HALF) = w;
            asm volatile("" ::: "memory");
            if (i + DEPTH < 16) { EPM_LOAD(i + DEPTH); asm volatile("" ::: "memory"); }
        }
#undef EPM_LOAD
#undef EPM_ROW
    }
};
struct EpiMergeChain {
    static constexpr bool PERM = true, AFTER_DRAIN = false, CHAIN = true; static constexpr int BPERM = 2;
    const unsigned char* MG; bf16_t* O; const unsigned char* FF;
    __device__ __forceinline__ void chain(f32x4 (&acc)[2][2][4][2], const Unit& u, int wr, int wc, int fr, int fq) const {
        constexpr int DEPTH = 4;
#define EPC_GOFF(i) ((unsigned)((((i) >> 2) * HALF + ((i) & 3) * 16) * 8704))
#define EPC_OOFF(i) ((unsigned)((((i) >> 2) * HALF + ((i) & 3) * 16) * 1024))
        asm volatile("" : "+v"(fr), "+v"(fq));
        const bool last = (u.sub == 3);
        const unsigned gbase = (unsigned)(u.pm * BM + wr * 64 + fr) * 8704u + (unsigned)(u.pn * BM + wc * 64 + 16 * fq);
        const unsigned obase = (unsigned)(u.pm * BM + wr * 64 + fr) * 1024u + (unsigned)(u.pn * BM + wc * 64 + 16 * fq);
        const unsigned go = last ? 0u : 3072u + 1024u * (unsigned)u.sub;
        const unsigned gn = (u.sub < 2) ? go + 1024u : 0u, nmask = last ? 0u : 0xffffffffu;
        const unsigned char* nbase = last ? FF : MG;
        const float keep = last ? 0.f : 1.f;
        u32x4 gq[8], gr[8];
#define EPC_LOAD(i) do { const unsigned o_ = gbase + EPC_GOFF(i); gq[i] = *(const u32x4*)(MG + (o_ + go)); gr[i] = *(const u32x4*)(nbase + ((o_ + gn) & nmask)); } while (0)
#define EPC_S4(dst_, g_, r_) do { dst_[0] = (float)((g_) & 0xffu) * __builtin_amdgcn_rcpf((float)((r_) & 0xffu)); dst_[1] = (float)(((g_) >> 8) & 0xffu) * __builtin_amdgcn_rcpf((float)(((r_) >> 8) & 0xffu)); \
        dst_[2] = (float)(((g_) >> 16) & 0xffu) * __builtin_amdgcn_rcpf((float)(((r_) >> 16) & 0xffu)); dst_[3] = (float)((g_) >> 24) * __builtin_amdgcn_rcpf((float)((r_) >> 24)); } while (0)
#pragma unroll
        for (int i = 0; i < DEPTH; ++i) EPC_LOAD(i);
        asm volatile("" ::: "memory");
#pragma unroll
        for (int i = 0; i < 8; ++i) {
            const int ai = i >> 2, m = i & 3;
            const u32x4 g = gq[i], r = gr[i];
            f32x4 s0, s1, s2, s3;
            EPC_S4(s0, g.x, r.x); EPC_S4(s1, g.y, r.y); EPC_S4(s2, g.z, r.z); EPC_S4(s3, g.w, r.w);
            const f32x4 v0 = acc[ai][0][m][0] * s0, v1 = acc[ai][0][m][1] * s1, v2 = acc[ai][1][m][0] * s2, v3 = acc[ai][1][m][1] * s3;
            if (last) {
                u32x4 w0, w1; w0.x = cvt_pk_bf16(v0[0], v0[1]); w0.y = cvt_pk_bf16(v0[2], v0[3]); w0.z = cvt_pk_bf16(v1[0], v1[1]); w0.w = cvt_pk_bf16(v1[2], v1[3]);
                w1.x = cvt_pk_bf16(v2[0], v2[1]); w1.y = cvt_pk_bf16(v2[2], v2[3]); w1.z = cvt_pk_bf16(v3[0], v3[1]); w1.w = cvt_pk_bf16(v3[2], v3[3]);
                *(u32x4*)(O + (obase + EPC_OOFF(i))) = w0; *(u32x4*)(O + (obase + EPC_OOFF(i)) + 8) = w1;
            }
            acc[ai][0][m][0] = v0 * keep; acc[ai][0][m][1] = v1 * keep; acc[ai][1][m][0] = v2 * keep; acc[ai][1][m][1] = v3 * keep;
            asm volatile("" : "+v"(acc[ai][0][m][0]), "+v"(acc[ai][0][m][1]), "+v"(acc[ai][1][m][0]), "+v"(acc[ai][1][m][1]) :: "memory");
            if (i + DEPTH < 8) { EPC_LOAD(i + DEPTH); asm volatile("" ::: "memory"); }
        }
#undef EPC_LOAD
#undef EPC_S4
#undef EPC_GOFF
#undef EPC_OOFF
    }
};
struct EpiOutF32 {
    static constexpr bool PERM = true, AFTER_DRAIN = false;
    const float* xin; float* out;
    __device__ __forceinline__ void operator()(const f32x4 (&acc)[2][2][4][2], const Unit& u, int wr, int wc, int fr, int fq) const {
        asm volatile("" : "+v"(fr), "+v"(fq));
        const int row0 = u.pm * BM + wr * 64 + fr, col0 = u.pn * BM + wc * 32 + 8 * fq;
        constexpr int DEPTH = 8;
        f32x4 x0q[16], x1q[16];
#define EPO_OFF(i) ((size_t)(row0 + ((i) >> 3) * HALF + (((i) >> 1) & 3) * 16) * 1024 + col0 + ((i) & 1) * HALF)
#define EPO_LOAD(i) do { const size_t off_ = EPO_OFF(i); x0q[i] = *(const f32x4*)(xin + off_); x1q[i] = *(const f32x4*)(xin + off_ + 4); } while (0)
#pragma unroll
        for (int i = 0; i < DEPTH; ++i) EPO_LOAD(i);
        asm volatile("" ::: "memory");
#pragma unroll
        for (int i = 0; i < 16; ++i) {
            const int ai = i >> 3, m = (i >> 1) & 3, bj = i & 1;
            const size_t off = EPO_OFF(i);
            *(f32x4*)(out + off) = x0q[i] + acc[ai][bj][m][0]; *(f32x4*)(out + off + 4) = x1q[i] + acc[ai][bj][m][1];
            asm volatile("" ::: "memory");
            if (i + DEPTH < 16) { EPO_LOAD(i + DEPTH); asm volatile("" ::: "memory"); }
        }
#undef EPO_LOAD
#undef EPO_OFF
    }
};

template <bool FINAL> struct EpiOutNorm {
    static constexpr bool PERM = true, AFTER_DRAIN = false;
    const float* xin; float* out; const float* g; float* SS; unsigned* CNT; bf16_t* Hn; unsigned* AM; signed char* H8; float* SH;
    __device__ __forceinline__ void operator()(f32x4 (&acc)[2][2][4][2], const Unit& u, int wr, int wc, int fr, int fq) const {
        asm volatile("" : "+v"(fr), "+v"(fq));
        const int row0 = u.pm * BM + wr * 64 + fr, col0 = u.pn * BM + wc * 32 + 8 * fq;
        constexpr int DEPTH = FINAL ? 8 : 4;
        f32x4 gv[2][2];
        if constexpr (!FINAL) {
#pragma unroll
            for (int bj = 0; bj < 2; ++bj)
#pragma unroll
                for (int n = 0; n < 2; ++n) gv[bj][n] = *(const f32x4*)(g + col0 + bj * HALF + 4 * n);
        }
        f32x4 x0q[16], x1q[16];
#define EPN_OFF(i) ((size_t)(row0 + ((i) >> 3) * HALF + (((i) >> 1) & 3) * 16) * 1024 + col0 + ((i) & 1) * HALF)
#define EPN_LOAD(i) do { const size_t off_ = EPN_OFF(i); x0q[i] = *(const f32x4*)(xin + off_); x1q[i] = *(const f32x4*)(xin + off_ + 4); } while (0)
#pragma unroll
        for (int i = 0; i < DEPTH; ++i) EPN_LOAD(i);
        asm volatile("" ::: "memory");
#pragma unroll
        for (int i = 0; i < 16; ++i) {
            const int ai = i >> 3, m = (i >> 1) & 3, bj = i & 1;
            acc[ai][bj][m][0] += x0q[i]; acc[ai][bj][m][1] += x1q[i];
            asm volatile("" ::: "memory");
            if (i + DEPTH < 16) { EPN_LOAD(i + DEPTH); asm volatile("" ::: "memory"); }
            if (bj == 1) {
                float q = 0.f;
#pragma unroll
                for (int b2 = 0; b2 < 2; ++b2)
#pragma unroll
                    for (int n = 0; n < 2; ++n) { const f32x4 v = acc[ai][b2][m][n]; q += (v[0] * v[0] + v[1] * v[1]) + (v[2] * v[2] + v[3] * v[3]); }
                q += __shfl_xor(q, 16); q += __shfl_xor(q, 32);
                if (fq == 0) atomicAdd(SS + row0 + ai * HALF + m * 16, q);
                if constexpr (!FINAL) {
                    float am = 0.f;
#pragma unroll
                    for (int b2 = 0; b2 < 2; ++b2)
#pragma unroll
                        for (int n = 0; n < 2; ++n) { const f32x4 v = acc[ai][b2][m][n] * gv[b2][n]; am = fmaxf(am, fmaxf(fmaxf(fabsf(v[0]), fabsf(v[1])), fmaxf(fabsf(v[2]), fabsf(v[3])))); }
                    am = fmaxf(am, __shfl_xor(am, 16)); am = fmaxf(am, __shfl_xor(am, 32));
                    if (fq == 0) atomicMax(AM + row0 + ai * HALF + m * 16, __float_as_uint(am));
                }
            }
        }
        asm volatile("s_waitcnt vmcnt(0)" ::: "memory");
        unsigned* cnt = CNT + 16 * u.pm;
        if (fr == 0 && fq == 0) {
            __hip_atomic_fetch_add(cnt, 1u, __ATOMIC_RELAXED, __HIP_MEMORY_SCOPE_AGENT);
            unsigned spins = 0;
            while (__hip_atomic_load(cnt, __ATOMIC_RELAXED, __HIP_MEMORY_SCOPE_AGENT) < 32u) { __builtin_amdgcn_s_sleep(2); if (++spins > (1u << 20)) break; }
        }
        asm volatile("" ::: "memory");
        if constexpr (FINAL) {
#pragma unroll
            for (int bj = 0; bj < 2; ++bj)
#pragma unroll
                for (int n = 0; n < 2; ++n) gv[bj][n] = *(const f32x4*)(g + col0 + bj * HALF + 4 * n);
        } else asm volatile("" : "+v"(gv[0][0]), "+v"(gv[0][1]), "+v"(gv[1][0]), "+v"(gv[1][1]));
#pragma unroll
        for (int ai = 0; ai < 2; ++ai)
#pragma unroll
            for (int m = 0; m < 4; ++m) {
                const int row = row0 + ai * HALF + m * 16;
                const float ss = __hip_atomic_load(SS + row, __ATOMIC_RELAXED, __HIP_MEMORY_SCOPE_AGENT);
                const float rstd = 1.0f / sqrtf(ss * (1.f / 1024.f) + 1e-6f);
                float qs = 0.f;
                if constexpr (!FINAL) {
                    const float am = __uint_as_float(__hip_atomic_load(AM + row, __ATOMIC_RELAXED, __HIP_MEMORY_SCOPE_AGENT));
                    qs = am > 0.f ? 127.f / am : 0.f;
                    if (u.pn == 0 && wc == 0 && fq == 0) SH[row] = am * rstd * (1.f / 127.f);
                }
#pragma unroll
                for (int bj = 0; bj < 2; ++bj) {
                    const size_t off = (size_t)row * 1024 + col0 + bj * HALF;
                    const f32x4 y0 = acc[ai][bj][m][0] * rstd * gv[bj][0], y1 = acc[ai][bj][m][1] * rstd * gv[bj][1];
                    if constexpr (FINAL) { *(f32x4*)(out + off) = y0; *(f32x4*)(out + off + 4) = y1; }
                    else {
                        *(f32x4*)(out + off) = acc[ai][bj][m][0]; *(f32x4*)(out + off + 4) = acc[ai][bj][m][1];
                        u32x2 q8; q8.x = q8x4(acc[ai][bj][m][0] * gv[bj][0], qs); q8.y = q8x4(acc[ai][bj][m][1] * gv[bj][1], qs);
                        *(u32x2*)(H8 + off) = q8;
                    }
                }
            }
#undef EPN_LOAD
#undef EPN_OFF
    }
};
struct MergeOrder : StaticOrder {
    __device__ bool next(int i, Unit& u) const { const bool ok = StaticOrder::next(i >> 2, u); u.sub = i & 3; return ok; }
};

template <class E, class = void> struct epi_bperm { static constexpr int value = E::PERM ? 1 : 0; };
template <class E> struct epi_bperm<E, decltype((void)E::BPERM)> { static constexpr int value = E::BPERM; };
template <class E, class = void> struct epi_chain { static constexpr bool value = false; };
template <class E> struct epi_chain<E, decltype((void)E::CHAIN)> { static constexpr bool value = E::CHAIN; };
template <class Epi, class Sched, class Gemm, bool ALIGN_EPI = false, bool SP2 = false>
__device__ __forceinline__ void gemm_phase(PG8_LAS unsigned char* lds, const Gemm g, const Sched& S, const Epi& E) {
    const int tid = TIDX, wid = __builtin_amdgcn_readfirstlane(tid >> 6), lane = tid & 63, wr = wid >> 2, wc = wid & 3, fr = lane & 15, fq = lane >> 4;
    constexpr int K = Gemm::K, nt = K / BK, lda = Gemm::lda, ldb = Gemm::ldb;
    constexpr int BP = epi_bperm<Epi>::value;
    unsigned voffA[2], voffB[2], voffB1[2];
#pragma unroll
    for (int i = 0; i < 2; ++i) { int R, C; stage_rc(tid * 16 + i * 8192, R, C);
        voffA[i] = (unsigned)(R * lda + C) * 2u;
        if constexpr (BP == 2) { const int w_ = R >> 5, n_ = (R >> 4) & 1, j_ = R & 15, cb_ = w_ * 64 + 16 * (j_ >> 2) + 4 * n_ + (j_ & 3);
            voffB[i] = (unsigned)(cb_ * ldb + C) * 2u; voffB1[i] = voffB[i]; }
        else { const int Rb = (BP == 1) ? ((R & ~31) + perm32(R & 31)) : R; voffB[i] = (unsigned)(Rb * ldb + C) * 2u; voffB1[i] = voffB[i]; } }
    const size_t kstep = (size_t)(BK * 2);
    const size_t hstepA = (size_t)HALF * lda * 2, hstepB = (size_t)HALF * ldb * 2, hB1 = (BP == 2) ? (size_t)8 * ldb * 2 : hstepB;
    const size_t tstepA = 2 * hstepA, tstepB = 2 * hstepB;
    const unsigned ldsw = (unsigned)wid * 1024u;
    const int aoff = lds_byte(wr * 64 + fr, fq * 8), boff = lds_byte(wc * 32 + fr, fq * 8);
#define PG8_SA(b, h) (((b) * 2 + (h)) * HTB)
#define PG8_SB(b, h) ((4 + (b) * 2 + (h)) * HTB)
#define PG8_STAGE(bufoff, gbase, voff) do { _Pragma("unroll") for (int _i = 0; _i < 2; ++_i) \
        __builtin_amdgcn_global_load_lds((const unsigned*)((const char*)(gbase) + (voff)[_i]), (PG8_LAS unsigned*)(lds + (bufoff) + ldsw + _i * 8192), 16, 0, 0); } while (0)
#define PG8_LDA(dst, b, h) do { _Pragma("unroll") for (int m = 0; m < 4; ++m) _Pragma("unroll") for (int k = 0; k < 2; ++k) dst[m][k] = *(const PG8_LAS bf16x8*)(lds + PG8_SA(b, h) + aoff + m * 2048 + k * 1024); } while (0)
#define PG8_LDB(dst, b, h) do { _Pragma("unroll") for (int n = 0; n < 2; ++n) _Pragma("unroll") for (int k = 0; k < 2; ++k) dst[n][k] = *(const PG8_LAS bf16x8*)(lds + PG8_SB(b, h) + boff + n * 2048 + k * 1024); } while (0)
#define PG8_MMA(ai, bj, At, Bt) do { __builtin_amdgcn_s_setprio(1); _Pragma("unroll") for (int m = 0; m < 4; ++m) _Pragma("unroll") for (int n = 0; n < 2; ++n) _Pragma("unroll") for (int k = 0; k < 2; ++k) \
        acc[ai][bj][m][n] = Gemm::i8 ? ::mfma16i8_g(Bt[n][k], At[m][k], acc[ai][bj][m][n]) : ::mfma16_g(Bt[n][k], At[m][k], acc[ai][bj][m][n]); __builtin_amdgcn_s_setprio(0); } while (0)
#define PG8_WAIT_V(n) asm volatile("s_waitcnt vmcnt(" #n ")" ::: "memory")
#define PG8_WAIT_L(n) asm volatile("s_waitcnt lgkmcnt(" #n ")" ::: "memory")
#define PG8_BAR __builtin_amdgcn_s_barrier()
#define PG8_SCHED __builtin_amdgcn_sched_barrier(0)
    Unit cur, nxt; int ui = 0;
    if (!S.next(0, cur)) return;
    f32x4 acc[2][2][4][2];
#pragma unroll
    for (int a = 0; a < 2; ++a)
#pragma unroll
        for (int b = 0; b < 2; ++b)
#pragma unroll
            for (int m = 0; m < 4; ++m)
#pragma unroll
                for (int n = 0; n < 2; ++n) acc[a][b][m][n] = (f32x4){0.f, 0.f, 0.f, 0.f};
    bf16x8 At[4][2], B0[2][2], B1[2][2];
    const char* cA = (const char*)g.A + (size_t)cur.pm * tstepA + (size_t)cur.sub * g.a_sub; const char* cB = (const char*)g.Bt + (size_t)cur.pn * tstepB + (size_t)cur.sub * g.b_sub;
    S.a_ready(cur);
    if constexpr (SP2) {
        PG8_STAGE(PG8_SB(0, 0), cB, voffB); PG8_STAGE(PG8_SB(0, 1), cB + hB1, voffB1); PG8_STAGE(PG8_SA(0, 0), cA, voffA); PG8_STAGE(PG8_SA(0, 1), cA + hstepA, voffA);
        if (wr == 1) PG8_BAR;
        PG8_WAIT_V(2); PG8_BAR;
        PG8_STAGE(PG8_SB(1, 0), cB + kstep, voffB); PG8_STAGE(PG8_SA(1, 0), cA + kstep, voffA); PG8_STAGE(PG8_SB(1, 1), cB + hB1 + kstep, voffB1);
        PG8_WAIT_V(6); PG8_BAR;
    } else {
        PG8_STAGE(PG8_SB(0, 0), cB, voffB); PG8_STAGE(PG8_SA(0, 0), cA, voffA); PG8_STAGE(PG8_SB(0, 1), cB + hB1, voffB1); PG8_STAGE(PG8_SA(0, 1), cA + hstepA, voffA);
        if (wr == 1) PG8_BAR;
        PG8_WAIT_V(4); PG8_BAR;
        PG8_STAGE(PG8_SB(1, 0), cB + kstep, voffB); PG8_STAGE(PG8_SA(1, 0), cA + kstep, voffA); PG8_STAGE(PG8_SB(1, 1), cB + hB1 + kstep, voffB1);
        PG8_WAIT_V(6); PG8_BAR;
    }
    for (;;) {
        const bool has_next = S.next(ui + 1, nxt);
        const char* nA = has_next ? (const char*)g.A + (size_t)nxt.pm * tstepA + (size_t)nxt.sub * g.a_sub : cA; const char* nB = has_next ? (const char*)g.Bt + (size_t)nxt.pn * tstepB + (size_t)nxt.sub * g.b_sub : cB;
        for (int t = 0; t < nt; t += 2) {
            const bool last = (t == nt - 2);
            const char* a1 = cA + (size_t)(t + 1) * kstep;
            const char* a2 = last ? nA : cA + (size_t)(t + 2) * kstep; const char* b2 = last ? nB : cB + (size_t)(t + 2) * kstep;
            const char* a3 = a2 + kstep; const char* b3 = b2 + kstep;
            if (last && has_next) S.a_ready(nxt);
            if constexpr (SP2) {
            PG8_LDB(B0, 0, 0); PG8_LDB(B1, 0, 1); PG8_SCHED; PG8_LDA(At, 0, 0); PG8_STAGE(PG8_SA(1, 1), a1 + hstepA, voffA);
            PG8_WAIT_V(8); PG8_WAIT_L(0); PG8_BAR; PG8_MMA(0, 0, At, B0); PG8_MMA(0, 1, At, B1); PG8_BAR; PG8_SCHED;
            PG8_LDA(At, 0, 1); PG8_STAGE(PG8_SB(0, 0), b2, voffB); PG8_STAGE(PG8_SB(0, 1), b2 + hB1, voffB1); PG8_STAGE(PG8_SA(0, 0), a2, voffA);
            PG8_WAIT_V(8); PG8_WAIT_L(0); PG8_BAR; PG8_MMA(1, 0, At, B0); PG8_MMA(1, 1, At, B1); PG8_BAR; PG8_SCHED;
            PG8_LDB(B0, 1, 0); PG8_LDB(B1, 1, 1); PG8_SCHED; PG8_LDA(At, 1, 0); PG8_STAGE(PG8_SA(0, 1), a2 + hstepA, voffA);
            PG8_WAIT_V(8); PG8_WAIT_L(0); PG8_BAR; PG8_MMA(0, 0, At, B0); PG8_MMA(0, 1, At, B1); PG8_BAR; PG8_SCHED;
            PG8_LDA(At, 1, 1); PG8_STAGE(PG8_SB(1, 0), b3, voffB); PG8_STAGE(PG8_SB(1, 1), b3 + hB1, voffB1); PG8_STAGE(PG8_SA(1, 0), a3, voffA);
            PG8_WAIT_V(8); PG8_WAIT_L(0); PG8_BAR; PG8_MMA(1, 0, At, B0); PG8_MMA(1, 1, At, B1); PG8_BAR; PG8_SCHED;
            } else {
            PG8_LDB(B0, 0, 0); PG8_SCHED; PG8_LDA(At, 0, 0); PG8_STAGE(PG8_SA(1, 1), a1 + hstepA, voffA);
            PG8_WAIT_L(8); PG8_BAR; PG8_WAIT_L(0); PG8_MMA(0, 0, At, B0); PG8_BAR; PG8_SCHED;
            PG8_LDB(B1, 0, 1); PG8_STAGE(PG8_SB(0, 0), b2, voffB);
            PG8_BAR; PG8_WAIT_L(0); PG8_MMA(0, 1, At, B1); PG8_BAR;
            PG8_LDA(At, 0, 1); PG8_STAGE(PG8_SA(0, 0), a2, voffA);
            PG8_BAR; PG8_WAIT_L(0); PG8_MMA(1, 0, At, B0); PG8_BAR; PG8_SCHED;
            PG8_STAGE(PG8_SB(0, 1), b2 + hB1, voffB1);
            PG8_WAIT_V(6); PG8_BAR; PG8_MMA(1, 1, At, B1); PG8_BAR;
            PG8_LDB(B0, 1, 0); PG8_SCHED; PG8_LDA(At, 1, 0); PG8_STAGE(PG8_SA(0, 1), a2 + hstepA, voffA);
            PG8_WAIT_L(8); PG8_BAR; PG8_WAIT_L(0); PG8_MMA(0, 0, At, B0); PG8_BAR; PG8_SCHED;
            PG8_LDB(B1, 1, 1); PG8_STAGE(PG8_SB(1, 0), b3, voffB);
            PG8_BAR; PG8_WAIT_L(0); PG8_MMA(0, 1, At, B1); PG8_BAR;
            PG8_LDA(At, 1, 1); PG8_STAGE(PG8_SA(1, 0), a3, voffA);
            PG8_BAR; PG8_WAIT_L(0); PG8_MMA(1, 0, At, B0); PG8_BAR; PG8_SCHED;
            PG8_STAGE(PG8_SB(1, 1), b3 + hB1, voffB1);
            PG8_WAIT_V(6); PG8_BAR; PG8_MMA(1, 1, At, B1); PG8_BAR;
            }
        }
        if constexpr (ALIGN_EPI) { if (wr == 0) PG8_BAR; }
        if constexpr (epi_chain<Epi>::value) { E.chain(acc, cur, wr, wc, fr, fq); S.done(cur); }
        else if constexpr (!Epi::AFTER_DRAIN) { E(acc, cur, wr, wc, fr, fq); S.done(cur); }
        if (!has_next) break;
        if constexpr (!epi_chain<Epi>::value) {
#pragma unroll
        for (int a = 0; a < 2; ++a)
#pragma unroll
            for (int b = 0; b < 2; ++b)
#pragma unroll
                for (int m = 0; m < 4; ++m)
#pragma unroll
                    for (int n = 0; n < 2; ++n) acc[a][b][m][n] = (f32x4){0.f, 0.f, 0.f, 0.f};
        }
        cur = nxt; cA = nA; cB = nB; ++ui;
        if constexpr (ALIGN_EPI) { if (wr == 1) PG8_BAR; }
    }
    PG8_WAIT_V(0);
    if constexpr (!ALIGN_EPI) { if (wr == 0) PG8_BAR; }
    PG8_BAR;
    if constexpr (Epi::AFTER_DRAIN) { E.fused(acc, cur, wr, wc, fr, fq, lds, wid, lane); S.done(cur); }
#undef PG8_SA
#undef PG8_SB
#undef PG8_STAGE
#undef PG8_LDA
#undef PG8_LDB
#undef PG8_MMA
#undef PG8_WAIT_V
#undef PG8_WAIT_L
#undef PG8_BAR
#undef PG8_SCHED
}
}

typedef const __attribute__((address_space(4))) Args* KArgs;
__device__ __forceinline__ void make_ctx(Ctx& c) {
    KArgs ap = (KArgs)__builtin_amdgcn_kernarg_segment_ptr();
    asm volatile("" : "+s"(ap));
    c.x = ap->in[0]; c.norm_g = ap->in[1]; c.w_in = ap->in[2]; c.w_fourier = ap->in[3]; c.conv_w = ap->in[4]; c.conv_b = ap->in[5]; c.conv_ln_g = ap->in[6]; c.conv_ln_b = ap->in[7];
    c.w_pw = ap->in[8]; c.w_pool = ap->in[9]; c.pool_scale = ap->in[10]; c.w_branch = ap->in[11]; c.w_gate = ap->in[12]; c.b_gate = ap->in[13]; c.w_out = ap->in[14]; c.final_g = ap->in[15];
    c.out = ap->out;
    unsigned char* ws = ap->ws;
    c.WinT = (bf16_t*)(ws + WS_WIN); c.WgT = (bf16_t*)(ws + WS_WG); c.WbT = (bf16_t*)(ws + WS_WB); c.WoT = (bf16_t*)(ws + WS_WO); c.WfT = (bf16_t*)(ws + WS_WF); c.WpwT = (bf16_t*)(ws + WS_WPW); c.WpoolT = (bf16_t*)(ws + WS_WPOOL);
    c.TW = (float2*)(ws + WS_TW); c.RC = (float*)(ws + WS_RC); c.RS = (float*)(ws + WS_RS); c.RH = (_Float16*)(ws + WS_RH);
    c.H = (bf16_t*)(ws + WS_H); c.Z = (bf16_t*)(ws + WS_Z); c.P = (bf16_t*)(ws + WS_P); c.FY = (unsigned*)(ws + WS_FY); c.LSE = (float*)(ws + WS_LSE); c.SS = (float*)(ws + WS_SS); c.CNT = (unsigned*)(ws + WS_CNT); c.FF = ws + WS_FF;
    c.AM = (unsigned*)(ws + WS_AM); c.SH = (float*)(ws + WS_SH); c.SW = (float*)(ws + WS_SW); c.H8 = (signed char*)(ws + WS_H8); c.Wg8 = (signed char*)(ws + WS_WG); c.Win8 = (signed char*)(ws + WS_WIN) + (size_t)DEPTH * DIN * DM; c.SWI = (float*)(ws + WS_SWI);
}
constexpr int NPHASES = 1 + 5 * DEPTH;

#define XB_TMO      128
#define XB_XCNT(j)  (256  + 64 * (j))
#define XB_XSUB(j)  (1280 + 64 * (j))
#define XB_XGEN(j)  (2304 + 64 * (j))
#define XB_TOP      3328
#define XB_TOPGEN   3392
#define XCD_BAR_WORDS 3456
#define XB_SPIN_CAP (1u << 18)
#define LAS __attribute__((address_space(3)))

__device__ __forceinline__ unsigned xb_ld(unsigned* p)              { return __hip_atomic_load(p, __ATOMIC_RELAXED, __HIP_MEMORY_SCOPE_AGENT); }
__device__ __forceinline__ unsigned xb_add(unsigned* p, unsigned v) { return __hip_atomic_fetch_add(p, v, __ATOMIC_RELAXED, __HIP_MEMORY_SCOPE_AGENT); }
__device__ __forceinline__ unsigned xb_xcc_id() { return (unsigned)__builtin_amdgcn_s_getreg((3 << 11) | 20) & 0xFu; }
#define XB_SPIN(cond, bar) do { unsigned _sp = 0; while (cond) { __builtin_amdgcn_s_sleep(1); \
    if ((++_sp & 255u) == 0u) { if (xb_ld(&(bar)[XB_TMO])) break; if (_sp > XB_SPIN_CAP) { atomicAdd(&(bar)[XB_TMO], 1u); break; } } } } while (0)

struct XcdBarrier {
    unsigned* bar; unsigned x;
    volatile LAS unsigned* st;
};

__device__ __forceinline__ XcdBarrier xcd_barrier_post(unsigned* bar, volatile LAS unsigned* st) {
    XcdBarrier b; b.bar = bar; b.x = xb_xcc_id(); b.st = st;
    if (threadIdx.x == 0) (void)xb_add(&bar[XB_XCNT(b.x)], 1u);
    return b;
}
__device__ __forceinline__ void xcd_barrier_complete(unsigned* bar, unsigned x, unsigned& nloc, unsigned& nx) {
    const unsigned G = gridDim.x * gridDim.y * gridDim.z;
    unsigned sum, cnt, mine, sp = 0u;
    for (;;) {
        sum = 0u; cnt = 0u; mine = 0u;
#pragma unroll
        for (unsigned j = 0; j < 16; ++j) { const unsigned c = xb_ld(&bar[XB_XCNT(j)]); sum += c; cnt += (c > 0u) ? 1u : 0u; mine = (j == x) ? c : mine; }
        if (sum == G) break;
        __builtin_amdgcn_s_sleep(1);
        if ((++sp & 255u) == 0u) { if (xb_ld(&bar[XB_TMO])) break; if (sp > XB_SPIN_CAP) { atomicAdd(&bar[XB_TMO], 1u); break; } }
    }
    nloc = mine > 0u ? mine : 1u; nx = cnt > 0u ? cnt : 1u;
}

__device__ __forceinline__ void xcd_barrier(const XcdBarrier& b) {
    asm volatile("s_waitcnt vmcnt(0)" ::: "memory");
    __syncthreads();
    if (threadIdx.x == 0) {
        unsigned* bar = b.bar;
        __builtin_amdgcn_s_waitcnt(0);
        unsigned nloc = b.st[0], nx = b.st[1];
        if (nloc == 0u) { xcd_barrier_complete(bar, b.x, nloc, nx); b.st[0] = nloc; b.st[1] = nx; }
        const unsigned old = xb_add(&bar[XB_XSUB(b.x)], 1u);
        const unsigned gen = old / nloc;
        if (old + 1u == (gen + 1u) * nloc) {
            __builtin_amdgcn_fence(__ATOMIC_RELEASE, "agent");
            asm volatile("s_waitcnt vmcnt(0)" ::: "memory");
            const unsigned og = xb_add(&bar[XB_TOP], 1u);
            const unsigned tg = og / nx;
            if (og + 1u == (tg + 1u) * nx) xb_add(&bar[XB_TOPGEN], 1u);
            else XB_SPIN(xb_ld(&bar[XB_TOPGEN]) == tg, bar);
            __builtin_amdgcn_fence(__ATOMIC_ACQUIRE, "agent");
            xb_add(&bar[XB_XGEN(b.x)], 1u);
            asm volatile("s_waitcnt vmcnt(0)" ::: "memory");
        } else {
            XB_SPIN(xb_ld(&bar[XB_XGEN(b.x)]) == gen, bar);
            __builtin_amdgcn_fence(__ATOMIC_ACQUIRE, "agent");
            asm volatile("s_waitcnt vmcnt(0)" ::: "memory");
        }
    }
    __syncthreads();
}


template <int L, int Q>
__device__ __forceinline__ void layer_phase(unsigned char* lds_raw) {
    constexpr int l = L;
    Ctx c; make_ctx(c);
    if constexpr (Q == 0) {
        pg8::StaticOrder S; S.init(MT, DIN, (int)gridDim.x, BIDX);
        {
            typedef pg8::GemmT<DM / 2, DM / 2, DM / 2, 0, 0, true> GT; GT g{(const bf16_t*)c.H8, (const bf16_t*)(c.Win8 + (size_t)l * DIN * DM)};
            pg8::EpiZI8 E{c.Z, DIN, c.SH, c.SWI + (size_t)l * DIN};
            pg8::gemm_phase<pg8::EpiZI8, pg8::StaticOrder, GT, true, true>((PG8_LAS unsigned char*)lds_raw, g, S, E);
        }
        {
            const int G_ = (int)gridDim.x, c_ = BIDX, nfull = (MT / 256) * (DIN / 256) % G_;
            const int nidle = (nfull == 0) ? G_ : G_ - nfull, j_ = (nfull == 0) ? c_ : c_ - nfull;
            constexpr int g_lo = (l == 0) ? TR_WIN : TR_PER_LAYER + TR_WIN, g_hi = (l == 0) ? TR_PER_LAYER : 2 * TR_PER_LAYER;
            constexpr int nstrips = (l == 0) ? 64 + DIN / 64 : 64;
            if (l < 2 && j_ >= 0) {
                for (int s_ = j_; s_ < nstrips; s_ += nidle) { if (s_ < 64) convert_strip(c, (float*)lds_raw, l, s_); else convert_strip(c, (float*)lds_raw, 1, s_); }
                const int jf = (nstrips % nidle == 0 || nstrips % nidle > nidle - 8) ? 0 : nstrips % nidle;
                if (j_ >= jf) convert_items(c, (float*)lds_raw, g_lo, g_hi, j_ - jf, nidle - jf);
            }
        }
    } else if constexpr (Q == 1) {
        constexpr int NTK = NB * 64;
        attn_phase_mfma(c, lds_raw, true);
        __builtin_amdgcn_sched_barrier(0);
        for (int u = BIDX; u < NTK; u += gridDim.x) tok_unit_mfma(c, l, u, lds_raw);
        __builtin_amdgcn_sched_barrier(0);
        fft1_phase_wave(c, lds_raw);
    } else if constexpr (Q == 3) {
        fft2_phase_mfma(c, l, lds_raw);
        phase_combine(c);
        __syncthreads();
        typedef pg8::GemmT<DM / 2, DM / 2, DM / 2, 0, 0, true> GT; GT g{(const bf16_t*)c.H8, (const bf16_t*)(c.Wg8 + (size_t)l * 4096 * DM)}; pg8::StaticOrder S; S.init(MT, 4096, (int)gridDim.x, BIDX);
        pg8::EpiGateU8 E{(unsigned char*)c.Z, c.b_gate + (size_t)l * 4096, c.SH, c.SW + (size_t)l * 4096};
        pg8::gemm_phase<pg8::EpiGateU8, pg8::StaticOrder, GT, true, true>((PG8_LAS unsigned char*)lds_raw, g, S, E);
    } else if constexpr (Q == 4) {
        typedef pg8::GemmT<DM, 256, 256, 512, 1024 * 256 * 2> GT; GT g{c.P, c.WbT + (size_t)l * 4 * 1024 * 256}; pg8::MergeOrder S; S.init(MT, DM, (int)gridDim.x, BIDX);
        pg8::EpiMergeChain E{(const unsigned char*)c.Z, c.H, c.FF};
        pg8::gemm_phase<pg8::EpiMergeChain, pg8::MergeOrder, GT, true, true>((PG8_LAS unsigned char*)lds_raw, g, S, E);
    } else if constexpr (Q == 5) {
        typedef pg8::GemmT<DM, DM, DM, 0, 0> GT; GT g{c.H, c.WoT + (size_t)l * DM * DM}; pg8::StaticOrder S; S.init(MT, DM, (int)gridDim.x, BIDX);
        typedef pg8::EpiOutNorm<(l + 1 == DEPTH)> EP;
        EP E{(l == 0) ? c.x : c.out, c.out, (l + 1 < DEPTH) ? c.norm_g + (size_t)(l + 1) * DM : c.final_g, c.SS + (size_t)l * MT, c.CNT + (size_t)l * 128 * 16, c.H, c.AM, c.H8, c.SH};
        pg8::gemm_phase<EP, pg8::StaticOrder, GT, true, true>((PG8_LAS unsigned char*)lds_raw, g, S, E);
    }
}

__global__ void __launch_bounds__(NTHREADS, 2) fwd_kernel(Args a) {
    extern __shared__ __attribute__((aligned(16))) unsigned char lds_raw[];
    const int lo = a.ph_lo, hi = a.ph_hi;
    volatile LAS unsigned* bst = (volatile LAS unsigned*)(lds_raw + LDS_BYTES - 16);
    if (threadIdx.x < 4) bst[threadIdx.x] = 0u;
    __syncthreads();
    XcdBarrier bar = xcd_barrier_post((unsigned*)(a.ws + WS_CTL), bst);
#define RUN_PHASE(k, ...) do { if (lo <= (k) && (k) < hi) { __VA_ARGS__; if ((k) + 1 < hi) xcd_barrier(bar); } } while (0)
    RUN_PHASE(0, { Ctx c; make_ctx(c); phase_pre(c, (float*)lds_raw); phase_norm_bf16(c.x, c.norm_g, c.H, c.H8, c.SH); });
    RUN_PHASE(1, layer_phase<0, 0>(lds_raw));
    RUN_PHASE(2, layer_phase<0, 1>(lds_raw));
    RUN_PHASE(3, layer_phase<0, 3>(lds_raw));
    RUN_PHASE(4, layer_phase<0, 4>(lds_raw));
    RUN_PHASE(5, layer_phase<0, 5>(lds_raw));
    RUN_PHASE(6, layer_phase<1, 0>(lds_raw));
    RUN_PHASE(7, layer_phase<1, 1>(lds_raw));
    RUN_PHASE(8, layer_phase<1, 3>(lds_raw));
    RUN_PHASE(9, layer_phase<1, 4>(lds_raw));
    RUN_PHASE(10, layer_phase<1, 5>(lds_raw));
#undef RUN_PHASE
}

extern "C" void kernel_launch(void* const* d_in, const int* in_sizes, int n_in, void* d_out, int out_size, void* d_ws, size_t ws_size, hipStream_t stream) {
    static int grid = 0;
    if (grid == 0) {
        if (n_in != 16 || in_sizes[0] != MT * DM || out_size != MT * DM || ws_size < WS_END) {
            fprintf(stderr, "kernel_launch: unexpected shapes: n_in %d in0 %d out %d ws %zu (need %zu)\n", n_in, n_in > 0 ? in_sizes[0] : -1, out_size, ws_size, (size_t)WS_END);
            grid = -1; return;
        }
        int dev = 0, cus = 0, per_cu = 0;
        hipGetDevice(&dev); hipDeviceGetAttribute(&cus, hipDeviceAttributeMultiprocessorCount, dev);
        if (hipFuncSetAttribute((const void*)fwd_kernel, hipFuncAttributeMaxDynamicSharedMemorySize, LDS_BYTES) != hipSuccess) { fprintf(stderr, "kernel_launch: hipFuncSetAttribute failed\n"); grid = -1; return; }
        hipOccupancyMaxActiveBlocksPerMultiprocessor(&per_cu, (const void*)fwd_kernel, NTHREADS, LDS_BYTES);
        if (per_cu < 1) { fprintf(stderr, "kernel_launch: occupancy query says %d blocks/CU\n", per_cu); per_cu = 1; }
        (void)hipGetLastError();
        grid = cus;
    }
    if (grid < 0) return;
    if (hipMemsetAsync((char*)d_ws + WS_CTL, 0, 16384, stream) != hipSuccess) { fprintf(stderr, "kernel_launch: hipMemsetAsync failed\n"); return; }
    Args a{};
    for (int i = 0; i < 16; ++i) a.in[i] = (const float*)d_in[i];
    a.out = (float*)d_out; a.ws = (unsigned char*)d_ws;
#if ONE_LAUNCH
    a.ph_lo = 0; a.ph_hi = NPHASES;
    void* args[] = {&a};
    hipError_t e = hipLaunchCooperativeKernel((const void*)fwd_kernel, dim3(grid), dim3(NTHREADS), args, LDS_BYTES, stream);
    if (e != hipSuccess) fprintf(stderr, "kernel_launch: cooperative launch failed: %s (grid %d)\n", hipGetErrorString(e), grid);
#else
    for (int ph = 0; ph < NPHASES; ++ph) {
        a.ph_lo = ph; a.ph_hi = ph + 1;
        hipLaunchKernelGGL(fwd_kernel, dim3(grid), dim3(NTHREADS), LDS_BYTES, stream, a);
    }
#endif
}
```

Measured before the change: 1.565 ms.

## Fuse GLU into input-projection epilogue and prefetch across FFT, conv and combine phases

The input-projection epilogue now applies the GLU for the conv branch directly, writing a half-width activated result, and its row and column scales are preloaded before the last MMA step. The weight-conversion step is changed to interleave the GLU columns so value and gate land in adjacent pairs. Several phases (FFT stage 1, FFT stage 2, conv token units) now prefetch the next unit's global data while the current one computes, and the DFT fragments move from registers into LDS. The combine loop is unrolled by four to batch its loads, the conv FIR loop is reordered, and the residual store is moved before the counter spin-wait. Together these aim to hide memory latency and cut redundant traffic, at the cost of more register pressure and extra LDS use.

```diff
diff --git a/kernel.hip b/kernel.hip
--- a/kernel.hip
+++ b/kernel.hip
@@ -119,7 +119,7 @@
                         else { r -= 16; it.W = c.w_pool + (size_t)(l * 4 + r) * 4096; it.WT = c.WpoolT + (size_t)(l * 4 + r) * 4096; it.K = 64; it.N = 64; r = 0; } } } } } }
     const int nnb = it.N / 64; it.kb = r / nnb; it.nb = r % nnb; return it;
 }
-__device__ __forceinline__ void convert_i8_strip(const float* W, int ldw, signed char* WT, float* SWp, float* scr) {
+__device__ __forceinline__ void convert_i8_strip(const float* W, int ldw, signed char* WT, float* SWp, float* scr, int rmul, int radd) {
     const int t = TIDX, kg = t >> 6, nn = t & 63;
     float am = 0.f;
 #pragma unroll 1
@@ -135,7 +135,7 @@
     if (t < 64) { float m = scr[t];
 #pragma unroll
         for (int k = 1; k < 8; ++k) m = fmaxf(m, scr[k * 64 + t]);
-        scr[512 + t] = m; SWp[t] = m * (1.f / 127.f); }
+        scr[512 + t] = m; SWp[rmul * t + radd] = m * (1.f / 127.f); }
     __syncthreads();
     const float cm = scr[512 + nn], inv = cm > 0.f ? 127.f / cm : 0.f;
     __syncthreads();
@@ -154,15 +154,16 @@
           const unsigned* sp = (const unsigned*)(scr + 1024 + (8 * kc) * 65 + on);
           u32x2 o; o.x = (sp[0] & 0xffu) | ((sp[65] & 0xffu) << 8) | ((sp[2 * 65] & 0xffu) << 16) | (sp[3 * 65] << 24);
           o.y = (sp[4 * 65] & 0xffu) | ((sp[5 * 65] & 0xffu) << 8) | ((sp[6 * 65] & 0xffu) << 16) | (sp[7 * 65] << 24);
-          *(u32x2*)(WT + (size_t)on * DM + kb * 64 + 8 * kc) = o; }
+          *(u32x2*)(WT + (ptrdiff_t)(rmul * on + radd) * DM + kb * 64 + 8 * kc) = o; }
         __syncthreads();
     }
 }
 __device__ __forceinline__ void convert_strip(const Ctx& c, float* scr, int l, int s) {
     if (s < 64) { const int n = s >> 4, cs = (s & 15) * 64;
-        convert_i8_strip(c.w_gate + (size_t)(l * 4 + n) * DM * DM + cs, DM, c.Wg8 + ((size_t)l * 4096 + n * 1024 + cs) * DM, c.SW + (size_t)l * 4096 + n * 1024 + cs, scr); }
+        convert_i8_strip(c.w_gate + (size_t)(l * 4 + n) * DM * DM + cs, DM, c.Wg8 + ((size_t)l * 4096 + n * 1024 + cs) * DM, c.SW + (size_t)l * 4096 + n * 1024 + cs, scr, 1, 0); }
     else { const int cs = (s - 64) * 64;
-        convert_i8_strip(c.w_in + (size_t)l * DM * DIN + cs, DIN, c.Win8 + ((size_t)l * DIN + cs) * DM, c.SWI + (size_t)l * DIN + cs, scr); }
+        const int rmul = (cs >= ZB && cs < ZQ) ? 2 : 1, radd = (cs >= ZB && cs < ZB + 256) ? cs - ZB : ((cs >= ZB + 256 && cs < ZQ) ? cs - ZB - 511 : 0);
+        convert_i8_strip(c.w_in + (size_t)l * DM * DIN + cs, DIN, c.Win8 + ((size_t)l * DIN + cs) * DM, c.SWI + (size_t)l * DIN + cs, scr, rmul, radd); }
 }
 __device__ __forceinline__ void convert_items(const Ctx& c, float* scr, int g_lo, int g_hi, int first, int stride) {
     const int t = TIDX, kk0 = t >> 6, nn = t & 63;
@@ -353,8 +354,8 @@
             const int rp = id % 192, dc8 = id / 192;
 #pragma unroll
             for (int e = 0; e < 4; ++e) {
-                Vt[(8 * dc8 + 2 * e) * 194 + rp] = (va[i][e] & 0xffffu) | (vb[i][e] << 16);
-                Vt[(8 * dc8 + 2 * e + 1) * 194 + rp] = (va[i][e] >> 16) | (vb[i][e] & 0xffff0000u);
+                Vt[(8 * dc8 + 2 * e) * 194 + rp] = __builtin_amdgcn_perm(vb[i][e], va[i][e], 0x05040100u);
+                Vt[(8 * dc8 + 2 * e + 1) * 194 + rp] = __builtin_amdgcn_perm(vb[i][e], va[i][e], 0x07060302u);
             }
         }
         __syncthreads();
@@ -474,6 +475,13 @@
     LASP unsigned char* TB = (LASP unsigned char*)lds_raw;
     LASP unsigned char* TA = (LASP unsigned char*)(lds_raw + 16384);
     const int t = TIDX, lane = t & 63, wave = __builtin_amdgcn_readfirstlane(t >> 6), fr = lane & 15, fq = lane >> 4;
+    const int nunits = NB * 4 * 64;
+    bf16x8 ua[4][2]; float2 twv[2][2];
+#define FT_LOAD(uu_) do { const int s2_ = (uu_) & 63, bg_ = (uu_) >> 6, g_ = bg_ & 3, b_ = bg_ >> 2; \
+        _Pragma("unroll") for (int m = 0; m < 4; ++m) _Pragma("unroll") for (int ks = 0; ks < 2; ++ks) \
+            ua[m][ks] = *(const bf16x8*)(c.Z + (size_t)(b_ * SEQ + 64 * (16 * m + fr) + s2_) * DIN + ZA + 64 * g_ + 32 * ks + 8 * fq); \
+        _Pragma("unroll") for (int mp = 0; mp < 2; ++mp) _Pragma("unroll") for (int q = 0; q < 2; ++q) twv[mp][q] = c.TW[((16 * (2 * mp + q) + fr) * s2_) & 4095]; } while (0)
+    { const int u0 = (int)BIDX * 8 + wave; if (u0 < nunits) FT_LOAD(u0); }
 #pragma unroll 1
     for (int i = 0; i < 5; ++i) {
         const int ft = wave * 5 + i;
@@ -485,19 +493,9 @@
     __syncthreads();
 #define FT_B(ks_, n_, w_) (*(const LASP bf16x8*)(TB + ((((ks_) * 4 + (n_)) * 2 + (w_)) * 64 + lane) * 16))
 #define FT_A(mb_, ks_, w_) (*(const LASP bf16x8*)(TA + ((((mb_) * 2 + (ks_)) * 3 + (w_)) * 64 + lane) * 16))
-    const int nunits = NB * 4 * 64;
     for (int u = (int)BIDX * 8 + wave; u < nunits; u += (int)gridDim.x * 8) {
-        const int s2 = u & 63, bg = u >> 6, g = bg & 3, b = bg >> 2;
-        bf16x8 ua[4][2];
-#pragma unroll
-        for (int m = 0; m < 4; ++m)
-#pragma unroll
-            for (int ks = 0; ks < 2; ++ks) ua[m][ks] = *(const bf16x8*)(c.Z + (size_t)(b * SEQ + 64 * (16 * m + fr) + s2) * DIN + ZA + 64 * g + 32 * ks + 8 * fq);
-        float2 twv[2][2];
-#pragma unroll
-        for (int mp = 0; mp < 2; ++mp)
-#pragma unroll
-            for (int q = 0; q < 2; ++q) twv[mp][q] = c.TW[((16 * (2 * mp + q) + fr) * s2) & 4095];
+        const int s2 = u & 63, bg = u >> 6;
+        if (u != (int)BIDX * 8 + wave) FT_LOAD(u);
 #pragma unroll 1
         for (int n = 0; n < 4; ++n) {
             f32x4 wre[4], wim[4];
@@ -544,6 +542,7 @@
     }
 #undef FT_A
 #undef FT_B
+#undef FT_LOAD
     __syncthreads();
 }
 
@@ -571,30 +570,31 @@
 __device__ __forceinline__ void fft2_phase_mfma(const Ctx& c, int l, unsigned char* lds_raw) {
     LASP unsigned char* F = (LASP unsigned char*)lds_raw;
     const int t = TIDX, lane = t & 63, wave = __builtin_amdgcn_readfirstlane(t >> 6), fr = lane & 15, fq = lane >> 4, g = wave >> 1, nh = wave & 1;
-    bf16x8 cF[4][2], sF[4][2];
-#pragma unroll
-    for (int m = 0; m < 4; ++m)
-#pragma unroll
-        for (int ks = 0; ks < 2; ++ks) { cF[m][ks] = dft_frag(16 * m + fr, 32 * ks, fq, false, 0); sF[m][ks] = dft_frag(16 * m + fr, 32 * ks, fq, false, 1); }
+    LASP unsigned char* T2 = (LASP unsigned char*)(lds_raw + 36864);
+#pragma unroll
+    for (int i = 0; i < 2; ++i) { const int ft = wave * 2 + i, m = ft >> 2, ks = (ft >> 1) & 1, which = ft & 1;
+        *(LASP bf16x8*)(T2 + (ft * 64 + lane) * 16) = dft_frag(16 * m + fr, 32 * ks, fq, false, which); }
+#define FT2(m_, ks_, w_) (*(const LASP bf16x8*)(T2 + ((((m_) * 2 + (ks_)) * 2 + (w_)) * 64 + lane) * 16))
     bf16x8 bwf[8][2];
     gemm64_ldb<8>(c.WfT + (size_t)l * 65536 + (size_t)(32 * wave) * 256, 256, bwf, fr, fq);
+    unsigned wq[2][2][8]; u32x2 gpq[4][2];
+#define F2_LOADW(uu_) do { const unsigned* src_ = c.FY + (size_t)((((uu_) >> 6) * 4 + g) * 64 + ((uu_) & 63)) * 4096; \
+        _Pragma("unroll") for (int nn = 0; nn < 2; ++nn) _Pragma("unroll") for (int ks = 0; ks < 2; ++ks) _Pragma("unroll") for (int j = 0; j < 8; ++j) \
+            wq[nn][ks][j] = src_[(32 * ks + 8 * fq + j) * 64 + 16 * (2 * nh + nn) + fr]; } while (0)
+#define F2_LOADG(uu_) do { _Pragma("unroll") for (int m = 0; m < 4; ++m) _Pragma("unroll") for (int n = 0; n < 2; ++n) \
+            gpq[m][n] = *(const u32x2*)(c.Z + ((size_t)((uu_) >> 6) * SEQ + ((uu_) & 63) + 64 * (16 * m + fr)) * DIN + ZG + 32 * wave + 16 * n + 4 * fq); } while (0)
+    { const int u0 = BIDX; if (u0 < NB * 64) { F2_LOADW(u0); F2_LOADG(u0); } }
+    __syncthreads();
     for (int u = BIDX; u < NB * 64; u += gridDim.x) {
-        const int b = u >> 6, k1 = u & 63;
-        const unsigned* src = c.FY + (size_t)((b * 4 + g) * 64 + k1) * 4096;
-        u32x2 gpq[4][2];
-#pragma unroll
-        for (int m = 0; m < 4; ++m)
-#pragma unroll
-            for (int n = 0; n < 2; ++n) gpq[m][n] = *(const u32x2*)(c.Z + ((size_t)b * SEQ + k1 + 64 * (16 * m + fr)) * DIN + ZG + 32 * wave + 16 * n + 4 * fq);
+        const int b = u >> 6, k1 = u & 63, un = u + (int)gridDim.x;
 #pragma unroll
         for (int nn = 0; nn < 2; ++nn) {
-            const int cp = 16 * (2 * nh + nn) + fr;
             bf16x8 bre[2], bim[2];
 #pragma unroll
             for (int ks = 0; ks < 2; ++ks) {
                 unsigned w[8];
 #pragma unroll
-                for (int j = 0; j < 8; ++j) w[j] = src[(32 * ks + 8 * fq + j) * 64 + cp];
+                for (int j = 0; j < 8; ++j) w[j] = wq[nn][ks][j];
                 u32x4 re, im;
 #pragma unroll
                 for (int e = 0; e < 4; ++e) { re[e] = (w[2 * e] & 0xffffu) | (w[2 * e + 1] << 16); im[e] = (w[2 * e] >> 16) | (w[2 * e + 1] & 0xffff0000u); }
@@ -606,10 +606,10 @@
 #pragma unroll
             for (int ks = 0; ks < 2; ++ks) {
 #pragma unroll
-                for (int m = 0; m < 4; ++m) dacc[m] = mfma16(bre[ks], cF[m][ks], dacc[m]);
+                for (int m = 0; m < 4; ++m) dacc[m] = mfma16(bre[ks], FT2(m, ks, 0), dacc[m]);
                 __builtin_amdgcn_sched_barrier(0);
 #pragma unroll
-                for (int m = 0; m < 4; ++m) dacc[m] = mfma16(bim[ks], sF[m][ks], dacc[m]);
+                for (int m = 0; m < 4; ++m) dacc[m] = mfma16(bim[ks], FT2(m, ks, 1), dacc[m]);
                 __builtin_amdgcn_sched_barrier(0);
             }
             asm volatile("s_nop 15" : "+v"(dacc[0]), "+v"(dacc[1]), "+v"(dacc[2]), "+v"(dacc[3]));
@@ -619,6 +619,7 @@
                 *(LASP u32x2*)(F + (16 * m + fr) * 528 + (g * 64 + 16 * (2 * nh + nn) + 4 * fq) * 2) = wv;
             }
         }
+        if (un < NB * 64) F2_LOADW(un);
         __syncthreads();
         f32x4 acc[4][2];
 #pragma unroll
@@ -635,22 +636,28 @@
                 u32x2 o; o.x = cvtpk(acc[m][n][0] * siluf_(bflo(gp.x)), acc[m][n][1] * siluf_(bfhi(gp.x))); o.y = cvtpk(acc[m][n][2] * siluf_(bflo(gp.y)), acc[m][n][3] * siluf_(bfhi(gp.y)));
                 *(u32x2*)(c.P + tok * DM + col) = o;
             }
+        if (un < NB * 64) F2_LOADG(un);
         __syncthreads();
     }
-}
-
-__device__ __forceinline__ void tok_unit_mfma(const Ctx& c, int l, int u, unsigned char* lds_raw) {
+#undef F2_LOADW
+#undef F2_LOADG
+#undef FT2
+}
+
+__device__ __forceinline__ void tok_load_glu(const Ctx& c, int u, u32x4 (&ga)[6], u32x4 (&gg)[6]) {
+    const int t = TIDX, b = u >> 6, s0 = (u & 63) * 64;
+#pragma unroll
+    for (int i = 0; i < 6; ++i) {
+        const int id = t + 512 * i, row = id >> 5, c8 = (id & 31) * 8, sp = s0 - 15 + row;
+        ga[i] = (u32x4){0u, 0u, 0u, 0u}; gg[i] = ga[i];
+        if (id < 94 * 32 && sp >= 0 && sp < SEQ) { const bf16_t* zr = c.Z + (size_t)(b * SEQ + sp) * DIN + ZB + c8; ga[i] = *(const u32x4*)zr; }
+    }
+}
+__device__ __forceinline__ void tok_unit_mfma(const Ctx& c, int l, int u, int un, u32x4 (&ga)[6], u32x4 (&gg)[6], unsigned char* lds_raw) {
     LASP float* A = (LASP float*)lds_raw;
     LASP unsigned char* Y = (LASP unsigned char*)(lds_raw + 96256);
     const int t = TIDX, lane = t & 63, wave = __builtin_amdgcn_readfirstlane(t >> 6), ch = t & 255, half = t >> 8, fr = lane & 15, fq = lane >> 4;
     const int b = u >> 6, s0 = (u & 63) * 64, tok0 = b * SEQ + s0;
-    u32x4 ga[6], gg[6];
-#pragma unroll
-    for (int i = 0; i < 6; ++i) {
-        const int id = t + 512 * i, row = id >> 5, c8 = (id & 31) * 8, sp = s0 - 15 + row;
-        ga[i] = (u32x4){0u, 0u, 0u, 0u}; gg[i] = ga[i];
-        if (id < 94 * 32 && sp >= 0 && sp < SEQ) { const bf16_t* zr = c.Z + (size_t)(b * SEQ + sp) * DIN + ZB + c8; ga[i] = *(const u32x4*)zr; gg[i] = *(const u32x4*)(zr + 256); }
-    }
     const int cp2 = 2 * (t & 127), tg16 = (t >> 7) * 16;
     f32x2 cw[31];
 #pragma unroll
@@ -669,10 +676,10 @@
         const int id = t + 512 * i;
         if (id < 94 * 32) {
             const int row = id >> 5, c8 = (id & 31) * 8;
-            const u32x4 a = ga[i], g4 = gg[i];
+            const u32x4 a = ga[i];
             f32x4 v0, v1;
-            v0[0] = bflo(a.x) * sigmoidf_(bflo(g4.x)); v0[1] = bfhi(a.x) * sigmoidf_(bfhi(g4.x)); v0[2] = bflo(a.y) * sigmoidf_(bflo(g4.y)); v0[3] = bfhi(a.y) * sigmoidf_(bfhi(g4.y));
-            v1[0] = bflo(a.z) * sigmoidf_(bflo(g4.z)); v1[1] = bfhi(a.z) * sigmoidf_(bfhi(g4.z)); v1[2] = bflo(a.w) * sigmoidf_(bflo(g4.w)); v1[3] = bfhi(a.w) * sigmoidf_(bfhi(g4.w));
+            v0[0] = bflo(a.x); v0[1] = bfhi(a.x); v0[2] = bflo(a.y); v0[3] = bfhi(a.y);
+            v1[0] = bflo(a.z); v1[1] = bfhi(a.z); v1[2] = bflo(a.w); v1[3] = bfhi(a.w);
             *(LASP f32x4*)(A + row * 256 + c8) = v0; *(LASP f32x4*)(A + row * 256 + c8 + 4) = v1;
         }
     }
@@ -683,13 +690,17 @@
         f32x2 rows[38];
 #pragma unroll
         for (int r = 0; r < 38; ++r) rows[r] = *(const LASP f32x2*)(A + (tg16 + cc * 8 + r) * 256 + cp2);
-#pragma unroll
-        for (int i = 0; i < 8; ++i) {
-            f32x2 acc = cb;
-#pragma unroll
-            for (int w = 0; w < 31; ++w) acc = __builtin_elementwise_fma(rows[i + w], cw[w], acc);
-            y[cc * 8 + i] = acc;
-        }
+        f32x2 ca[8];
+#pragma unroll
+        for (int i = 0; i < 8; ++i) ca[i] = cb;
+#pragma unroll
+        for (int w = 0; w < 31; ++w) {
+#pragma unroll
+            for (int i = 0; i < 8; ++i) ca[i] = __builtin_elementwise_fma(rows[i + w], cw[w], ca[i]);
+            __builtin_amdgcn_sched_barrier(0);
+        }
+#pragma unroll
+        for (int i = 0; i < 8; ++i) y[cc * 8 + i] = ca[i];
         __builtin_amdgcn_sched_barrier(0);
     }
     bf16x8 bw[8][2];
@@ -766,6 +777,7 @@
                 *(u32x2*)(c.P + tok * DM + 256 + col) = o;
             }
     }
+    if (un >= 0) tok_load_glu(c, un, ga, gg);
     __syncthreads();
     {
         const int gi = ch >> 6, sz = 2 << gi;
@@ -823,25 +835,36 @@
 
 __device__ __forceinline__ void phase_combine(const Ctx& c) {
     const int gt = BIDX * NTHREADS + TIDX, NT = gridDim.x * NTHREADS;
-    for (int idx = gt; idx < MT * 32; idx += NT) {
-        const size_t m = idx >> 5; const int c8 = (idx & 31) * 8, hI = c8 >> 6;
-        const float l0 = c.LSE[((size_t)0 * MT + m) * 4 + hI], l1 = c.LSE[((size_t)1 * MT + m) * 4 + hI], l2 = c.LSE[((size_t)2 * MT + m) * 4 + hI];
-        const float mx = fmaxf(l0, fmaxf(l1, l2));
-        const float e0 = __expf(l0 - mx), e1 = __expf(l1 - mx), e2 = __expf(l2 - mx), inv = __builtin_amdgcn_rcpf(e0 + e1 + e2);
-        const float a0 = e0 * inv, a1 = e1 * inv, a2 = e2 * inv;
-        const bf16_t* zr = c.Z + m * DIN;
-        const u32x4 o0 = *(const u32x4*)(zr + ZQ + (0 * 4 + hI) * 64 + (c8 & 63));
-        const u32x4 o1 = *(const u32x4*)(zr + ZQ + (1 * 4 + hI) * 64 + (c8 & 63));
-        const u32x4 o2 = *(const u32x4*)(zr + ZQ + (2 * 4 + hI) * 64 + (c8 & 63));
-        const u32x4 gp = *(const u32x4*)(zr + ZG + 512 + c8);
-        u32x4 res;
-#pragma unroll
-        for (int q = 0; q < 4; ++q) {
-            const float vlo = (a0 * bflo(o0[q]) + a1 * bflo(o1[q]) + a2 * bflo(o2[q])) * siluf_(bflo(gp[q]));
-            const float vhi = (a0 * bfhi(o0[q]) + a1 * bfhi(o1[q]) + a2 * bfhi(o2[q])) * siluf_(bfhi(gp[q]));
-            res[q] = pk2(vlo, vhi);
-        }
-        *(u32x4*)(c.P + m * DM + 512 + c8) = res;
+    constexpr int CU = 4;
+    for (int idx0 = gt; idx0 < MT * 32; idx0 += CU * NT) {
+        float l0[CU], l1[CU], l2[CU]; u32x4 o0[CU], o1[CU], o2[CU], gp[CU];
+#pragma unroll
+        for (int k = 0; k < CU; ++k) {
+            int idx = idx0 + k * NT; if (idx >= MT * 32) idx = idx0;
+            const size_t m = idx >> 5; const int c8 = (idx & 31) * 8, hI = c8 >> 6;
+            l0[k] = c.LSE[((size_t)0 * MT + m) * 4 + hI]; l1[k] = c.LSE[((size_t)1 * MT + m) * 4 + hI]; l2[k] = c.LSE[((size_t)2 * MT + m) * 4 + hI];
+            const bf16_t* zr = c.Z + m * DIN;
+            o0[k] = *(const u32x4*)(zr + ZQ + (0 * 4 + hI) * 64 + (c8 & 63));
+            o1[k] = *(const u32x4*)(zr + ZQ + (1 * 4 + hI) * 64 + (c8 & 63));
+            o2[k] = *(const u32x4*)(zr + ZQ + (2 * 4 + hI) * 64 + (c8 & 63));
+            gp[k] = *(const u32x4*)(zr + ZG + 512 + c8);
+        }
+#pragma unroll
+        for (int k = 0; k < CU; ++k) {
+            int idx = idx0 + k * NT; if (idx >= MT * 32) idx = idx0;
+            const size_t m = idx >> 5; const int c8 = (idx & 31) * 8;
+            const float mx = fmaxf(l0[k], fmaxf(l1[k], l2[k]));
+            const float e0 = __expf(l0[k] - mx), e1 = __expf(l1[k] - mx), e2 = __expf(l2[k] - mx), inv = __builtin_amdgcn_rcpf(e0 + e1 + e2);
+            const float a0 = e0 * inv, a1 = e1 * inv, a2 = e2 * inv;
+            u32x4 res;
+#pragma unroll
+            for (int q = 0; q < 4; ++q) {
+                const float vlo = (a0 * bflo(o0[k][q]) + a1 * bflo(o1[k][q]) + a2 * bflo(o2[k][q])) * siluf_(bflo(gp[k][q]));
+                const float vhi = (a0 * bfhi(o0[k][q]) + a1 * bfhi(o1[k][q]) + a2 * bfhi(o2[k][q])) * siluf_(bfhi(gp[k][q]));
+                res[q] = pk2(vlo, vhi);
+            }
+            *(u32x4*)(c.P + m * DM + 512 + c8) = res;
+        }
     }
 }
 
@@ -906,24 +929,36 @@
 struct EpiZI8 {
     static constexpr bool PERM = true, AFTER_DRAIN = false;
     bf16_t* O; int ldc; const float* SH; const float* SW;
-    __device__ __forceinline__ void operator()(const f32x4 (&acc)[2][2][4][2], const Unit& u, int wr, int wc, int fr, int fq) const {
+    struct Pre { f32x4 wv[2][2]; float rs[8]; };
+    __device__ __forceinline__ void pre(Pre& p, const Unit& u, int wr, int wc, int lane) const {
+        const int fr = lane & 15, fq = lane >> 4, row0 = u.pm * BM + wr * 64 + fr, col0 = u.pn * BM + wc * 32 + 8 * fq;
+#pragma unroll
+        for (int bj = 0; bj < 2; ++bj)
+#pragma unroll
+            for (int n = 0; n < 2; ++n) p.wv[bj][n] = *(const f32x4*)(SW + col0 + bj * HALF + 4 * n);
+#pragma unroll
+        for (int i = 0; i < 8; ++i) p.rs[i] = SH[row0 + (i >> 2) * HALF + (i & 3) * 16];
+    }
+    __device__ __forceinline__ void operator()(const f32x4 (&acc)[2][2][4][2], const Pre& p, const Unit& u, int wr, int wc, int fr, int fq) const {
         asm volatile("" : "+v"(fr), "+v"(fq));
         const int row0 = u.pm * BM + wr * 64 + fr, col0 = u.pn * BM + wc * 32 + 8 * fq;
-        f32x4 wv[2][2];
-#pragma unroll
-        for (int bj = 0; bj < 2; ++bj)
-#pragma unroll
-            for (int n = 0; n < 2; ++n) wv[bj][n] = *(const f32x4*)(SW + col0 + bj * HALF + 4 * n);
+        const bool glu = (u.pn * BM >= ZB) && (u.pn * BM < ZQ);
 #pragma unroll
         for (int ai = 0; ai < 2; ++ai)
 #pragma unroll
-            for (int m = 0; m < 4; ++m) { bf16_t* rowp = O + (size_t)(row0 + ai * HALF + m * 16) * ldc + col0;
-                const float rs = SH[row0 + ai * HALF + m * 16];
+            for (int m = 0; m < 4; ++m) { bf16_t* rowp = O + (size_t)(row0 + ai * HALF + m * 16) * ldc;
+                const float rs = p.rs[ai * 4 + m];
 #pragma unroll
                 for (int bj = 0; bj < 2; ++bj) {
-                    const f32x4 v0 = (__builtin_convertvector(__builtin_bit_cast(i32x4, acc[ai][bj][m][0]), f32x4) * wv[bj][0]) * rs, v1 = (__builtin_convertvector(__builtin_bit_cast(i32x4, acc[ai][bj][m][1]), f32x4) * wv[bj][1]) * rs;
-                    u32x4 w; w.x = cvt_pk_bf16(v0[0], v0[1]); w.y = cvt_pk_bf16(v0[2], v0[3]); w.z = cvt_pk_bf16(v1[0], v1[1]); w.w = cvt_pk_bf16(v1[2], v1[3]);
-                    *(u32x4*)(rowp + bj * HALF) = w; } }
+                    const f32x4 v0 = (__builtin_convertvector(__builtin_bit_cast(i32x4, acc[ai][bj][m][0]), f32x4) * p.wv[bj][0]) * rs, v1 = (__builtin_convertvector(__builtin_bit_cast(i32x4, acc[ai][bj][m][1]), f32x4) * p.wv[bj][1]) * rs;
+                    if (glu) {
+                        const float o0 = v0[0] * __builtin_amdgcn_rcpf(1.f + __builtin_amdgcn_exp2f(v0[1] * -1.44269504f)), o1 = v0[2] * __builtin_amdgcn_rcpf(1.f + __builtin_amdgcn_exp2f(v0[3] * -1.44269504f));
+                        const float o2 = v1[0] * __builtin_amdgcn_rcpf(1.f + __builtin_amdgcn_exp2f(v1[1] * -1.44269504f)), o3 = v1[2] * __builtin_amdgcn_rcpf(1.f + __builtin_amdgcn_exp2f(v1[3] * -1.44269504f));
+                        u32x2 w; w.x = cvt_pk_bf16(o0, o1); w.y = cvt_pk_bf16(o2, o3);
+                        *(u32x2*)(rowp + ZB + ((col0 + bj * HALF - ZB) >> 1)) = w;
+                    } else {
+                        u32x4 w; w.x = cvt_pk_bf16(v0[0], v0[1]); w.y = cvt_pk_bf16(v0[2], v0[3]); w.z = cvt_pk_bf16(v1[0], v1[1]); w.w = cvt_pk_bf16(v1[2], v1[3]);
+                        *(u32x4*)(rowp + col0 + bj * HALF) = w; } } }
     }
 };
 struct EpiGateU8 {
@@ -1113,8 +1148,19 @@
         }
         asm volatile("s_waitcnt vmcnt(0)" ::: "memory");
         unsigned* cnt = CNT + 16 * u.pm;
+        if (fr == 0 && fq == 0) __hip_atomic_fetch_add(cnt, 1u, __ATOMIC_RELAXED, __HIP_MEMORY_SCOPE_AGENT);
+        asm volatile("" ::: "memory");
+        float* ob = out + (size_t)row0 * 1024 + col0; asm volatile("" : "+v"(ob));
+        if constexpr (!FINAL) {
+#pragma unroll
+            for (int ai = 0; ai < 2; ++ai)
+#pragma unroll
+                for (int m = 0; m < 4; ++m)
+#pragma unroll
+                    for (int bj = 0; bj < 2; ++bj) { float* op = ob + ((ai * HALF + m * 16) * 1024 + bj * HALF);
+                        *(f32x4*)op = acc[ai][bj][m][0]; *(f32x4*)(op + 4) = acc[ai][bj][m][1]; asm volatile("" ::: "memory"); }
+        }
         if (fr == 0 && fq == 0) {
-            __hip_atomic_fetch_add(cnt, 1u, __ATOMIC_RELAXED, __HIP_MEMORY_SCOPE_AGENT);
             unsigned spins = 0;
             while (__hip_atomic_load(cnt, __ATOMIC_RELAXED, __HIP_MEMORY_SCOPE_AGENT) < 32u) { __builtin_amdgcn_s_sleep(2); if (++spins > (1u << 20)) break; }
         }
@@ -1144,7 +1190,6 @@
                     const f32x4 y0 = acc[ai][bj][m][0] * rstd * gv[bj][0], y1 = acc[ai][bj][m][1] * rstd * gv[bj][1];
                     if constexpr (FINAL) { *(f32x4*)(out + off) = y0; *(f32x4*)(out + off + 4) = y1; }
                     else {
-                        *(f32x4*)(out + off) = acc[ai][bj][m][0]; *(f32x4*)(out + off + 4) = acc[ai][bj][m][1];
                         u32x2 q8; q8.x = q8x4(acc[ai][bj][m][0] * gv[bj][0], qs); q8.y = q8x4(acc[ai][bj][m][1] * gv[bj][1], qs);
                         *(u32x2*)(H8 + off) = q8;
                     }
@@ -1160,6 +1205,8 @@
 
 template <class E, class = void> struct epi_bperm { static constexpr int value = E::PERM ? 1 : 0; };
 template <class E> struct epi_bperm<E, decltype((void)E::BPERM)> { static constexpr int value = E::BPERM; };
+template <class E, class = void> struct epi_pre { static constexpr bool value = false; struct Pre {}; };
+template <class E> struct epi_pre<E, decltype((void)sizeof(typename E::Pre))> { static constexpr bool value = true; typedef typename E::Pre Pre; };
 template <class E, class = void> struct epi_chain { static constexpr bool value = false; };
 template <class E> struct epi_chain<E, decltype((void)E::CHAIN)> { static constexpr bool value = E::CHAIN; };
 template <class Epi, class Sched, class Gemm, bool ALIGN_EPI = false, bool SP2 = false>
@@ -1193,6 +1240,7 @@
 #define PG8_SCHED __builtin_amdgcn_sched_barrier(0)
     Unit cur, nxt; int ui = 0;
     if (!S.next(0, cur)) return;
+    typename epi_pre<Epi>::Pre pre;
     f32x4 acc[2][2][4][2];
 #pragma unroll
     for (int a = 0; a < 2; ++a)
@@ -1235,7 +1283,9 @@
             PG8_LDB(B0, 1, 0); PG8_LDB(B1, 1, 1); PG8_SCHED; PG8_LDA(At, 1, 0); PG8_STAGE(PG8_SA(0, 1), a2 + hstepA, voffA);
             PG8_WAIT_V(8); PG8_WAIT_L(0); PG8_BAR; PG8_MMA(0, 0, At, B0); PG8_MMA(0, 1, At, B1); PG8_BAR; PG8_SCHED;
             PG8_LDA(At, 1, 1); PG8_STAGE(PG8_SB(1, 0), b3, voffB); PG8_STAGE(PG8_SB(1, 1), b3 + hB1, voffB1); PG8_STAGE(PG8_SA(1, 0), a3, voffA);
-            PG8_WAIT_V(8); PG8_WAIT_L(0); PG8_BAR; PG8_MMA(1, 0, At, B0); PG8_MMA(1, 1, At, B1); PG8_BAR; PG8_SCHED;
+            PG8_WAIT_V(8);
+            if constexpr (epi_pre<Epi>::value) { if (last) E.pre(pre, cur, wr, wc, lane); }
+            PG8_WAIT_L(0); PG8_BAR; PG8_MMA(1, 0, At, B0); PG8_MMA(1, 1, At, B1); PG8_BAR; PG8_SCHED;
             } else {
             PG8_LDB(B0, 0, 0); PG8_SCHED; PG8_LDA(At, 0, 0); PG8_STAGE(PG8_SA(1, 1), a1 + hstepA, voffA);
             PG8_WAIT_L(8); PG8_BAR; PG8_WAIT_L(0); PG8_MMA(0, 0, At, B0); PG8_BAR; PG8_SCHED;
@@ -1257,6 +1307,7 @@
         }
         if constexpr (ALIGN_EPI) { if (wr == 0) PG8_BAR; }
         if constexpr (epi_chain<Epi>::value) { E.chain(acc, cur, wr, wc, fr, fq); S.done(cur); }
+        else if constexpr (epi_pre<Epi>::value) { E(acc, pre, cur, wr, wc, fr, fq); S.done(cur); }
         else if constexpr (!Epi::AFTER_DRAIN) { E(acc, cur, wr, wc, fr, fq); S.done(cur); }
         if (!has_next) break;
         if constexpr (!epi_chain<Epi>::value) {
@@ -1400,7 +1451,8 @@
         constexpr int NTK = NB * 64;
         attn_phase_mfma(c, lds_raw, true);
         __builtin_amdgcn_sched_barrier(0);
-        for (int u = BIDX; u < NTK; u += gridDim.x) tok_unit_mfma(c, l, u, lds_raw);
+        { u32x4 ga[6], gg[6]; int u = BIDX; if (u < NTK) tok_load_glu(c, u, ga, gg);
+          for (; u < NTK; u += gridDim.x) { const int un = (u + (int)gridDim.x < NTK) ? u + (int)gridDim.x : -1; tok_unit_mfma(c, l, u, un, ga, gg, lds_raw); } }
         __builtin_amdgcn_sched_barrier(0);
         fft1_phase_wave(c, lds_raw);
     } else if constexpr (Q == 3) {
```

Result: faster. 1.529 ms (-2.4%).
